# Kernel tuning notes

Measured on AMD Instinct MI355X. Metric: run time of the kernel, lower is better.

## Reference

```python
"""Hybrid YOCO-style decoder trunk: gated short-convolution layers first, then
dilated sliding-window attention layers that all read one shared K/V.

Inputs:
  x          (BATCH, SEQ, D_MODEL) float32 residual stream
  positions  (BATCH, SEQ) int32 absolute positions (rotary phases)
  per-layer weights stacked along a leading layer axis
Output:
  (BATCH, SEQ, D_MODEL) residual stream after DEPTH layers.
"""
import jax, jax.numpy as jnp
from jax import lax

D_MODEL = 1024
BATCH = 4
SEQ = 4096
DEPTH = 2

N_CONV_LAYERS = DEPTH // 2
N_ATTN_LAYERS = DEPTH - N_CONV_LAYERS
CONV_WIDTH = 3
HEAD_DIM = 64
N_HEADS = D_MODEL // HEAD_DIM
BRANCHES = ((128, 1), (512, 4), (2048, 16))
N_BRANCHES = len(BRANCHES)
Q_WIDTH = N_BRANCHES * N_HEADS * HEAD_DIM
D_FF = -(-8 * D_MODEL // (3 * 256)) * 256
ROPE_THETA = 10000.0
RMS_EPS = 1e-6
NEG_INF = -1e30


def rms_norm(x, g):
    xf = x.astype(jnp.float32)
    y = xf * lax.rsqrt(jnp.mean(xf * xf, axis=-1, keepdims=True) + RMS_EPS)
    return (y * g.astype(jnp.float32)).astype(x.dtype)


def rope(t, positions):
    half = HEAD_DIM // 2
    inv_freq = ROPE_THETA ** (-jnp.arange(half, dtype=jnp.float32) / half)
    ang = positions.astype(jnp.float32)[..., None] * inv_freq
    cos = jnp.cos(ang)[:, :, None, :]
    sin = jnp.sin(ang)[:, :, None, :]
    t1 = t[..., :half].astype(jnp.float32)
    t2 = t[..., half:].astype(jnp.float32)
    out = jnp.concatenate([t1 * cos - t2 * sin, t2 * cos + t1 * sin], axis=-1)
    return out.astype(t.dtype)


def short_conv_mixer(x, w_in, conv_w, w_out):
    b_gate, c_gate, h = jnp.split(x @ w_in, 3, axis=-1)
    u = c_gate * h
    rhs = conv_w[:, None, :].astype(u.dtype)
    conv = lax.conv_general_dilated(
        u, rhs, window_strides=(1,), padding=[(CONV_WIDTH - 1, 0)],
        dimension_numbers=("NWC", "WIO", "NWC"), feature_group_count=u.shape[-1])
    return (b_gate * conv) @ w_out


def swiglu(x, w_gate_up, w_down):
    g, u = jnp.split(x @ w_gate_up, 2, axis=-1)
    return (jax.nn.silu(g) * u) @ w_down


def dilated_branch(q, k, v, window, dilation):
    """Causal dilated window attention: query t attends to t, t-d, ..., t-window.
    q, k, v: (B, S, H, Dh) (rotary already applied). Returns o (B,S,H,Dh), lse (B,S,H) f32."""
    band = window // dilation
    B, S, H, Dh = q.shape
    chunk = dilation * band
    Sp = -(-S // chunk) * chunk
    nb = Sp // chunk
    pad = ((0, 0), (0, Sp - S), (0, 0), (0, 0))

    def to_blocks(t):
        t = jnp.pad(t, pad).reshape(B, nb, band, dilation, H, Dh)
        return t.transpose(0, 3, 4, 1, 2, 5)

    def with_prev(t):
        prev = jnp.pad(t, ((0, 0), (0, 0), (0, 0), (1, 0), (0, 0), (0, 0)))[:, :, :, :-1]
        return jnp.concatenate([prev, t], axis=4)

    qb = to_blocks(q * (HEAD_DIM ** -0.5))
    kk = with_prev(to_blocks(k))
    vv = with_prev(to_blocks(v))
    s = jnp.einsum("brhnqd,brhnkd->brhnqk", qb, kk).astype(jnp.float32)
    qi = jnp.arange(band)[:, None]
    kj = jnp.arange(2 * band)[None, :]
    dist = qi + band - kj
    in_band = (dist >= 0) & (dist <= band)
    has_prev = (kj >= band)[None] | (jnp.arange(nb)[:, None, None] > 0)
    mask = in_band[None] & has_prev
    s = jnp.where(mask, s, NEG_INF)
    m = jnp.max(s, axis=-1)
    p = jnp.exp(s - m[..., None])
    l = jnp.sum(p, axis=-1)
    o = jnp.einsum("brhnqk,brhnkd->brhnqd", p, vv.astype(jnp.float32)) / l[..., None]
    lse = m + jnp.log(l)
    o = o.transpose(0, 3, 4, 1, 2, 5).reshape(B, Sp, H, Dh)[:, :S]
    lse = lse.transpose(0, 3, 4, 1, 2).reshape(B, Sp, H)[:, :S]
    return o, lse


def dilated_attention_mixer(x, positions, k_sh, v_sh, w_q, w_o):
    B, S, _ = x.shape
    q = (x @ w_q).reshape(B, S, N_BRANCHES * N_HEADS, HEAD_DIM)
    q = rope(q, positions).reshape(B, S, N_BRANCHES, N_HEADS, HEAD_DIM)
    outs, lses = [], []
    for g, (window, dilation) in enumerate(BRANCHES):
        o, lse = dilated_branch(q[:, :, g], k_sh[:, :, g], v_sh[:, :, g], window, dilation)
        outs.append(o)
        lses.append(lse)
    wts = jax.nn.softmax(jnp.stack(lses, axis=0), axis=0)
    o = jnp.einsum("gbsh,gbshd->bshd", wts, jnp.stack(outs, axis=0))
    return o.astype(x.dtype).reshape(B, S, N_HEADS * HEAD_DIM) @ w_o


def shared_kv(h, positions, kv_norm, w_kv):
    B, S, _ = h.shape
    kv = (rms_norm(h, kv_norm) @ w_kv).reshape(B, S, 2, N_BRANCHES * N_HEADS, HEAD_DIM)
    k = rope(kv[:, :, 0], positions).reshape(B, S, N_BRANCHES, N_HEADS, HEAD_DIM)
    v = kv[:, :, 1].reshape(B, S, N_BRANCHES, N_HEADS, HEAD_DIM)
    return k, v


def setup_inputs(seed: int = 0) -> dict:
    key = jax.random.key(seed)
    ks = jax.random.split(key, 20)
    f32 = jnp.float32

    def w(k, shape, fan_in):
        return jax.random.normal(k, shape, f32) * (fan_in ** -0.5)

    def gain(k, shape):
        return 1.0 + 0.05 * jax.random.normal(k, shape, f32)

    x = jax.random.normal(ks[0], (BATCH, SEQ, D_MODEL), f32)
    offset = jax.random.randint(ks[1], (BATCH, 1), 0, 4096, dtype=jnp.int32)
    positions = offset + jnp.arange(SEQ, dtype=jnp.int32)[None, :]
    nA, nB = N_CONV_LAYERS, N_ATTN_LAYERS
    return {
        "x": x,
        "positions": positions,
        "mix_norm_pre": gain(ks[2], (DEPTH, D_MODEL)),
        "mix_norm_post": gain(ks[3], (DEPTH, D_MODEL)),
        "ffn_norm_pre": gain(ks[4], (DEPTH, D_MODEL)),
        "ffn_norm_post": gain(ks[5], (DEPTH, D_MODEL)),
        "ffn_w_gate_up": w(ks[6], (DEPTH, D_MODEL, 2 * D_FF), D_MODEL),
        "ffn_w_down": w(ks[7], (DEPTH, D_FF, D_MODEL), D_FF),
        "conv_w_in": w(ks[8], (nA, D_MODEL, 3 * D_MODEL), D_MODEL),
        "conv_w": w(ks[9], (nA, CONV_WIDTH, D_MODEL), CONV_WIDTH),
        "conv_w_out": w(ks[10], (nA, D_MODEL, D_MODEL), D_MODEL),
        "kv_norm": gain(ks[11], (D_MODEL,)),
        "w_kv": w(ks[12], (D_MODEL, 2 * Q_WIDTH), D_MODEL),
        "w_q": w(ks[13], (nB, D_MODEL, Q_WIDTH), D_MODEL),
        "w_o": w(ks[14], (nB, N_HEADS * HEAD_DIM, D_MODEL), N_HEADS * HEAD_DIM),
    }


def reference(x, positions, mix_norm_pre, mix_norm_post, ffn_norm_pre, ffn_norm_post,
              ffn_w_gate_up, ffn_w_down, conv_w_in, conv_w, conv_w_out,
              kv_norm, w_kv, w_q, w_o):
    h = x
    for layer in range(DEPTH):
        if layer == N_CONV_LAYERS:
            k_sh, v_sh = shared_kv(h, positions, kv_norm, w_kv)
        hn = rms_norm(h, mix_norm_pre[layer])
        if layer < N_CONV_LAYERS:
            y = short_conv_mixer(hn, conv_w_in[layer], conv_w[layer], conv_w_out[layer])
        else:
            j = layer - N_CONV_LAYERS
            y = dilated_attention_mixer(hn, positions, k_sh, v_sh, w_q[j], w_o[j])
        h = h + rms_norm(y, mix_norm_post[layer])
        f = swiglu(rms_norm(h, ffn_norm_pre[layer]), ffn_w_gate_up[layer], ffn_w_down[layer])
        h = h + rms_norm(f, ffn_norm_post[layer])
    return h
```

## Files before the change

### kernel.hip

```cpp
#include <hip/hip_runtime.h>
#include <cstdio>
#include <cstdint>

#ifndef MK_PER_PHASE
#define MK_PER_PHASE 1
#endif

#ifndef EN_ALL
#define EN_ALL 1
#endif
#ifndef EN_P0
#define EN_P0 EN_ALL
#endif
#ifndef EN_G1
#define EN_G1 EN_ALL
#endif
#ifndef EN_CONV
#define EN_CONV EN_ALL
#endif
#ifndef EN_GF32
#define EN_GF32 EN_ALL
#endif
#ifndef EN_ROW
#define EN_ROW EN_ALL
#endif
#ifndef EN_UP
#define EN_UP EN_ALL
#endif
#ifndef EN_KVQ
#define EN_KVQ EN_ALL
#endif
#ifndef EN_ATT
#define EN_ATT EN_ALL
#endif
#ifndef EN_MIX
#define EN_MIX EN_ALL
#endif
#define LAS __attribute__((address_space(3)))
#define GAS __attribute__((address_space(1)))
typedef unsigned short bf16_t;
typedef short bf16x8 __attribute__((ext_vector_type(8)));
typedef short s16x4 __attribute__((ext_vector_type(4)));
typedef float f32x4 __attribute__((ext_vector_type(4)));
typedef float f32x2 __attribute__((ext_vector_type(2)));
typedef float f32x16 __attribute__((ext_vector_type(16)));
typedef unsigned u32x4 __attribute__((ext_vector_type(4)));
typedef unsigned u32x2 __attribute__((ext_vector_type(2)));

constexpr int BATCH = 4, SEQ = 4096, D = 1024, M = BATCH * SEQ, DFF = 2816, NQ = 3072, NH = 16, HD = 64;
constexpr int MH = M / 2;
constexpr float RMS_EPS = 1e-6f;
constexpr float QSCALE = 0.125f * 1.4426950408889634f;

namespace pg8 {
constexpr int BM = 256, BK = 64, HALF = 128, HTB = HALF * BK * 2, STAGE_BYTES = 8 * HTB, NXCD = 8, WGM = 8;
__host__ __device__ __forceinline__ int lds_byte(int r, int c) { const int st = (r >> 4) * 2 + (c >> 5), rr = r & 15, cc = c & 31, ob = rr * 64 + cc * 2; return st * 1024 + (ob ^ (((ob >> 9) & 1) << 5)); }
__host__ __device__ __forceinline__ void stage_rc(int b, int& R, int& C) { const int st = b / 1024, sb = b % 1024, swz = sb ^ (((sb >> 9) & 1) << 5); R = (st >> 1) * 16 + swz / 64; C = (st & 1) * 32 + (swz % 64) / 2; }
__host__ __device__ __forceinline__ int perm32(int rho) { const int n = rho >> 4, i = rho & 15; return 8 * (i >> 2) + 4 * n + (i & 3); }

struct Unit { int pm, pn; };
struct Gemm { const bf16_t* A; const bf16_t* Bt; int M, N, K; };

struct StaticOrder {
    int nM, nN, nwg, G, c;
    __host__ __device__ void init(int M_, int N_, int G_, int c_) { nM = M_ / BM; nN = N_ / BM; nwg = nM * nN; G = G_; c = c_; }
    __host__ __device__ bool next(int i, Unit& u) const {
        const long L = (long)i * G + c; if (L >= nwg) return false;
        int wgid = (int)L; { const int q = nwg / NXCD, r = nwg % NXCD, xcd = wgid % NXCD, off = wgid / NXCD; wgid = (xcd < r ? xcd * (q + 1) : r * (q + 1) + (xcd - r) * q) + off; }
        const int nig = WGM * nN, gid = wgid / nig, fm = gid * WGM, gsz = (nM - fm) < WGM ? (nM - fm) : WGM;
        u.pm = fm + ((wgid % nig) % gsz); u.pn = (wgid % nig) / gsz; return true;
    }
    __device__ __forceinline__ void a_ready(const Unit&) const {}
    __device__ __forceinline__ void done(const Unit&) const {}
};

__device__ __forceinline__ unsigned cvt_pk_bf16(float lo, float hi) { unsigned r; asm volatile("v_cvt_pk_bf16_f32 %0, %1, %2" : "=v"(r) : "v"(lo), "v"(hi)); return r; }

struct EpiF32 {
    static constexpr bool PERM = false, AFTER_DRAIN = false;
    float* C; int ldc;
    __device__ __forceinline__ void operator()(const f32x4 (&acc)[2][2][4][2], const Unit& u, int wr, int wc, int fr, int fq) const {
        const int row0 = u.pm * BM + wr * 64 + fr, col0 = u.pn * BM + wc * 32 + 4 * fq;
#pragma unroll
        for (int ai = 0; ai < 2; ++ai)
#pragma unroll
            for (int m = 0; m < 4; ++m) { float* rowp = C + (size_t)(row0 + ai * HALF + m * 16) * ldc + col0;
#pragma unroll
                for (int bj = 0; bj < 2; ++bj)
#pragma unroll
                    for (int n = 0; n < 2; ++n) *(f32x4*)(rowp + bj * HALF + n * 16) = acc[ai][bj][m][n]; }
    }
};
struct EpiConvIn {
    static constexpr bool PERM = true, AFTER_DRAIN = false;
    bf16_t* Bg; bf16_t* U;
    __device__ __forceinline__ void operator()(const f32x4 (&acc)[2][2][4][2], const Unit& u, int wr, int wc, int fr, int fq) const {
        const int row0 = u.pm * BM + wr * 64 + fr;
        if (u.pn < 4) {
            const int col0 = u.pn * BM + wc * 32 + 8 * fq;
#pragma unroll
            for (int ai = 0; ai < 2; ++ai)
#pragma unroll
                for (int m = 0; m < 4; ++m) { bf16_t* rowp = Bg + (size_t)(row0 + ai * HALF + m * 16) * D + col0;
#pragma unroll
                    for (int bj = 0; bj < 2; ++bj) { const f32x4 v0 = acc[ai][bj][m][0], v1 = acc[ai][bj][m][1];
                        u32x4 w; w.x = cvt_pk_bf16(v0[0], v0[1]); w.y = cvt_pk_bf16(v0[2], v0[3]); w.z = cvt_pk_bf16(v1[0], v1[1]); w.w = cvt_pk_bf16(v1[2], v1[3]);
                        *(u32x4*)(rowp + bj * HALF) = w; } }
        } else {
            const int col0 = (u.pn - 4) * HALF + wc * 32 + 8 * fq;
#pragma unroll
            for (int ai = 0; ai < 2; ++ai)
#pragma unroll
                for (int m = 0; m < 4; ++m) { bf16_t* rowp = U + (size_t)(row0 + ai * HALF + m * 16) * D + col0;
                    const f32x4 v0 = acc[ai][0][m][0] * acc[ai][1][m][0], v1 = acc[ai][0][m][1] * acc[ai][1][m][1];
                    u32x4 w; w.x = cvt_pk_bf16(v0[0], v0[1]); w.y = cvt_pk_bf16(v0[2], v0[3]); w.z = cvt_pk_bf16(v1[0], v1[1]); w.w = cvt_pk_bf16(v1[2], v1[3]);
                    *(u32x4*)rowp = w; }
        }
    }
};
struct EpiSwiGLU {
    static constexpr bool PERM = true, AFTER_DRAIN = false;
    bf16_t* Act;
    __device__ __forceinline__ static f32x4 silu_mul(f32x4 g, f32x4 u) {
        f32x4 o;
#pragma unroll
        for (int i = 0; i < 4; ++i) { const float e = __builtin_amdgcn_exp2f(g[i] * -1.4426950408889634f); o[i] = g[i] * __builtin_amdgcn_rcpf(1.0f + e) * u[i]; }
        return o;
    }
    __device__ __forceinline__ void operator()(const f32x4 (&acc)[2][2][4][2], const Unit& u, int wr, int wc, int fr, int fq) const {
        const int row0 = u.pm * BM + wr * 64 + fr, col0 = u.pn * HALF + wc * 32 + 8 * fq;
#pragma unroll
        for (int ai = 0; ai < 2; ++ai)
#pragma unroll
            for (int m = 0; m < 4; ++m) { bf16_t* rowp = Act + (size_t)(row0 + ai * HALF + m * 16) * DFF + col0;
                const f32x4 v0 = silu_mul(acc[ai][0][m][0], acc[ai][1][m][0]), v1 = silu_mul(acc[ai][0][m][1], acc[ai][1][m][1]);
                u32x4 w; w.x = cvt_pk_bf16(v0[0], v0[1]); w.y = cvt_pk_bf16(v0[2], v0[3]); w.z = cvt_pk_bf16(v1[0], v1[1]); w.w = cvt_pk_bf16(v1[2], v1[3]);
                *(u32x4*)rowp = w; }
    }
};
struct EpiKVQ {
    static constexpr bool PERM = true, AFTER_DRAIN = false;
    bf16_t* Kb; bf16_t* Vb; bf16_t* Qb; const float* rope;
    __device__ __forceinline__ void operator()(const f32x4 (&acc)[2][2][4][2], const Unit& u, int wr, int wc, int fr, int fq) const {
        const int part = u.pn / 12, tile = u.pn - part * 12;
        const int row0 = u.pm * BM + wr * 64 + fr, col0 = (4 * tile + wc) * HD + 8 * fq;
        bf16_t* base = Kb + (size_t)part * ((size_t)MH * NQ);
#pragma unroll
        for (int ai = 0; ai < 2; ++ai)
#pragma unroll
            for (int m = 0; m < 4; ++m) { const int row = row0 + ai * HALF + m * 16; bf16_t* rowp = base + (size_t)row * NQ + col0;
                f32x4 a0 = acc[ai][0][m][0], a1 = acc[ai][0][m][1], b0 = acc[ai][1][m][0], b1 = acc[ai][1][m][1];
                if (part != 1) { const float* rp = rope + (size_t)row * 64 + 8 * fq;
                    const f32x4 c0 = *(const f32x4*)rp, c1 = *(const f32x4*)(rp + 4), s0 = *(const f32x4*)(rp + 32), s1 = *(const f32x4*)(rp + 36);
                    const f32x4 x0 = a0 * c0 - b0 * s0, x1 = a1 * c1 - b1 * s1, y0 = b0 * c0 + a0 * s0, y1 = b1 * c1 + a1 * s1;
                    a0 = x0; a1 = x1; b0 = y0; b1 = y1; }
                u32x4 w; w.x = cvt_pk_bf16(a0[0], a0[1]); w.y = cvt_pk_bf16(a0[2], a0[3]); w.z = cvt_pk_bf16(a1[0], a1[1]); w.w = cvt_pk_bf16(a1[2], a1[3]);
                *(u32x4*)rowp = w;
                w.x = cvt_pk_bf16(b0[0], b0[1]); w.y = cvt_pk_bf16(b0[2], b0[3]); w.z = cvt_pk_bf16(b1[0], b1[1]); w.w = cvt_pk_bf16(b1[2], b1[3]);
                *(u32x4*)(rowp + 32) = w; }
    }
};

template <class Epi, class Sched, bool ALIGN_EPI = false, bool SP2 = false>
__device__ __forceinline__ void gemm_phase(LAS unsigned char* lds, const Gemm g, const Sched& S, const Epi& E) {
    const int tid = threadIdx.x, wid = __builtin_amdgcn_readfirstlane(tid >> 6), lane = tid & 63, wr = wid >> 2, wc = wid & 3, fr = lane & 15, fq = lane >> 4;
    const int K = g.K, nt = K / BK;
    unsigned voffA[2], voffB[2];
#pragma unroll
    for (int i = 0; i < 2; ++i) { int R, C; stage_rc(tid * 16 + i * 8192, R, C); const int Rb = Epi::PERM ? ((R & ~31) + perm32(R & 31)) : R;
        voffA[i] = (unsigned)(R * K + C) * 2u; voffB[i] = (unsigned)(Rb * K + C) * 2u; }
    const size_t kstep = (size_t)(BK * 2);
    const size_t hstep = (size_t)HALF * K * 2;
    const size_t tstep = 2 * hstep;
    const unsigned ldsw = (unsigned)wid * 1024u;
    const int aoff = lds_byte(wr * 64 + fr, fq * 8), boff = lds_byte(wc * 32 + fr, fq * 8);
#define PG8_SA(b, h) (((b) * 2 + (h)) * HTB)
#define PG8_SB(b, h) ((4 + (b) * 2 + (h)) * HTB)
#define PG8_STAGE(bufoff, gbase, voff) do { _Pragma("unroll") for (int _i = 0; _i < 2; ++_i) \
        __builtin_amdgcn_global_load_lds((const unsigned*)((const char*)(gbase) + (voff)[_i]), (LAS unsigned*)(lds + (bufoff) + ldsw + _i * 8192), 16, 0, 0); } while (0)
#define PG8_LDA(dst, b, h) do { _Pragma("unroll") for (int m = 0; m < 4; ++m) _Pragma("unroll") for (int k = 0; k < 2; ++k) dst[m][k] = *(const LAS bf16x8*)(lds + PG8_SA(b, h) + aoff + m * 2048 + k * 1024); } while (0)
#define PG8_LDB(dst, b, h) do { _Pragma("unroll") for (int n = 0; n < 2; ++n) _Pragma("unroll") for (int k = 0; k < 2; ++k) dst[n][k] = *(const LAS bf16x8*)(lds + PG8_SB(b, h) + boff + n * 2048 + k * 1024); } while (0)
#define PG8_MMA(ai, bj, At, Bt) do { __builtin_amdgcn_s_setprio(1); _Pragma("unroll") for (int m = 0; m < 4; ++m) _Pragma("unroll") for (int n = 0; n < 2; ++n) _Pragma("unroll") for (int k = 0; k < 2; ++k) \
        acc[ai][bj][m][n] = __builtin_amdgcn_mfma_f32_16x16x32_bf16(Bt[n][k], At[m][k], acc[ai][bj][m][n], 0, 0, 0); __builtin_amdgcn_s_setprio(0); } while (0)
#define PG8_WAIT_V(n) asm volatile("s_waitcnt vmcnt(" #n ")" ::: "memory")
#define PG8_WAIT_L(n) asm volatile("s_waitcnt lgkmcnt(" #n ")" ::: "memory")
#define PG8_BAR __builtin_amdgcn_s_barrier()
#define PG8_SCHED __builtin_amdgcn_sched_barrier(0)
    Unit cur, nxt; int ui = 0;
    if (!S.next(0, cur)) return;
    f32x4 acc[2][2][4][2];
#pragma unroll
    for (int a = 0; a < 2; ++a)
#pragma unroll
        for (int b = 0; b < 2; ++b)
#pragma unroll
            for (int m = 0; m < 4; ++m)
#pragma unroll
                for (int n = 0; n < 2; ++n) acc[a][b][m][n] = (f32x4){0.f, 0.f, 0.f, 0.f};
    bf16x8 At[4][2], B0[2][2], B1[2][2];
    const char* cA = (const char*)g.A + (size_t)cur.pm * tstep; const char* cB = (const char*)g.Bt + (size_t)cur.pn * tstep;
    S.a_ready(cur);
    if constexpr (SP2) {
        PG8_STAGE(PG8_SB(0, 0), cB, voffB); PG8_STAGE(PG8_SB(0, 1), cB + hstep, voffB); PG8_STAGE(PG8_SA(0, 0), cA, voffA); PG8_STAGE(PG8_SA(0, 1), cA + hstep, voffA);
        if (wr == 1) PG8_BAR;
        PG8_WAIT_V(2); PG8_BAR;
        PG8_STAGE(PG8_SB(1, 0), cB + kstep, voffB); PG8_STAGE(PG8_SA(1, 0), cA + kstep, voffA); PG8_STAGE(PG8_SB(1, 1), cB + hstep + kstep, voffB);
        PG8_WAIT_V(6); PG8_BAR;
    } else {
        PG8_STAGE(PG8_SB(0, 0), cB, voffB); PG8_STAGE(PG8_SA(0, 0), cA, voffA); PG8_STAGE(PG8_SB(0, 1), cB + hstep, voffB); PG8_STAGE(PG8_SA(0, 1), cA + hstep, voffA);
        if (wr == 1) PG8_BAR;
        PG8_WAIT_V(4); PG8_BAR;
        PG8_STAGE(PG8_SB(1, 0), cB + kstep, voffB); PG8_STAGE(PG8_SA(1, 0), cA + kstep, voffA); PG8_STAGE(PG8_SB(1, 1), cB + hstep + kstep, voffB);
        PG8_WAIT_V(6); PG8_BAR;
    }
    for (;;) {
        const bool has_next = S.next(ui + 1, nxt);
        const char* nA = has_next ? (const char*)g.A + (size_t)nxt.pm * tstep : cA; const char* nB = has_next ? (const char*)g.Bt + (size_t)nxt.pn * tstep : cB;
        for (int t = 0; t < nt; t += 2) {
            const bool last = (t == nt - 2);
            const char* a1 = cA + (size_t)(t + 1) * kstep;
            const char* a2 = last ? nA : cA + (size_t)(t + 2) * kstep; const char* b2 = last ? nB : cB + (size_t)(t + 2) * kstep;
            const char* a3 = a2 + kstep; const char* b3 = b2 + kstep;
            if (last && has_next) S.a_ready(nxt);
            if constexpr (SP2) {
            PG8_LDB(B0, 0, 0); PG8_LDB(B1, 0, 1); PG8_SCHED; PG8_LDA(At, 0, 0); PG8_STAGE(PG8_SA(1, 1), a1 + hstep, voffA);
            PG8_WAIT_V(8); PG8_WAIT_L(0); PG8_BAR; PG8_MMA(0, 0, At, B0); PG8_MMA(0, 1, At, B1); PG8_BAR; PG8_SCHED;
            PG8_LDA(At, 0, 1); PG8_STAGE(PG8_SB(0, 0), b2, voffB); PG8_STAGE(PG8_SB(0, 1), b2 + hstep, voffB); PG8_STAGE(PG8_SA(0, 0), a2, voffA);
            PG8_WAIT_V(8); PG8_WAIT_L(0); PG8_BAR; PG8_MMA(1, 0, At, B0); PG8_MMA(1, 1, At, B1); PG8_BAR; PG8_SCHED;
            PG8_LDB(B0, 1, 0); PG8_LDB(B1, 1, 1); PG8_SCHED; PG8_LDA(At, 1, 0); PG8_STAGE(PG8_SA(0, 1), a2 + hstep, voffA);
            PG8_WAIT_V(8); PG8_WAIT_L(0); PG8_BAR; PG8_MMA(0, 0, At, B0); PG8_MMA(0, 1, At, B1); PG8_BAR; PG8_SCHED;
            PG8_LDA(At, 1, 1); PG8_STAGE(PG8_SB(1, 0), b3, voffB); PG8_STAGE(PG8_SB(1, 1), b3 + hstep, voffB); PG8_STAGE(PG8_SA(1, 0), a3, voffA);
            PG8_WAIT_V(8); PG8_WAIT_L(0); PG8_BAR; PG8_MMA(1, 0, At, B0); PG8_MMA(1, 1, At, B1); PG8_BAR; PG8_SCHED;
            } else {
            PG8_LDB(B0, 0, 0); PG8_SCHED; PG8_LDA(At, 0, 0); PG8_STAGE(PG8_SA(1, 1), a1 + hstep, voffA);
            PG8_WAIT_L(8); PG8_BAR; PG8_WAIT_L(0); PG8_MMA(0, 0, At, B0); PG8_BAR; PG8_SCHED;
            PG8_LDB(B1, 0, 1); PG8_STAGE(PG8_SB(0, 0), b2, voffB);
            PG8_BAR; PG8_WAIT_L(0); PG8_MMA(0, 1, At, B1); PG8_BAR;
            PG8_LDA(At, 0, 1); PG8_STAGE(PG8_SA(0, 0), a2, voffA);
            PG8_BAR; PG8_WAIT_L(0); PG8_MMA(1, 0, At, B0); PG8_BAR; PG8_SCHED;
            PG8_STAGE(PG8_SB(0, 1), b2 + hstep, voffB);
            PG8_WAIT_V(6); PG8_BAR; PG8_MMA(1, 1, At, B1); PG8_BAR;
            PG8_LDB(B0, 1, 0); PG8_SCHED; PG8_LDA(At, 1, 0); PG8_STAGE(PG8_SA(0, 1), a2 + hstep, voffA);
            PG8_WAIT_L(8); PG8_BAR; PG8_WAIT_L(0); PG8_MMA(0, 0, At, B0); PG8_BAR; PG8_SCHED;
            PG8_LDB(B1, 1, 1); PG8_STAGE(PG8_SB(1, 0), b3, voffB);
            PG8_BAR; PG8_WAIT_L(0); PG8_MMA(0, 1, At, B1); PG8_BAR;
            PG8_LDA(At, 1, 1); PG8_STAGE(PG8_SA(1, 0), a3, voffA);
            PG8_BAR; PG8_WAIT_L(0); PG8_MMA(1, 0, At, B0); PG8_BAR; PG8_SCHED;
            PG8_STAGE(PG8_SB(1, 1), b3 + hstep, voffB);
            PG8_WAIT_V(6); PG8_BAR; PG8_MMA(1, 1, At, B1); PG8_BAR;
            }
        }
        if constexpr (ALIGN_EPI) { if (wr == 0) PG8_BAR; }
        if constexpr (!Epi::AFTER_DRAIN) { E(acc, cur, wr, wc, fr, fq); S.done(cur); }
        if (!has_next) break;
#pragma unroll
        for (int a = 0; a < 2; ++a)
#pragma unroll
            for (int b = 0; b < 2; ++b)
#pragma unroll
                for (int m = 0; m < 4; ++m)
#pragma unroll
                    for (int n = 0; n < 2; ++n) acc[a][b][m][n] = (f32x4){0.f, 0.f, 0.f, 0.f};
        cur = nxt; cA = nA; cB = nB; ++ui;
        if constexpr (ALIGN_EPI) { if (wr == 1) PG8_BAR; }
    }
    PG8_WAIT_V(0);
    if constexpr (!ALIGN_EPI) { if (wr == 0) PG8_BAR; }
    PG8_BAR;
#undef PG8_SA
#undef PG8_SB
#undef PG8_STAGE
#undef PG8_LDA
#undef PG8_LDB
#undef PG8_MMA
#undef PG8_WAIT_V
#undef PG8_WAIT_L
#undef PG8_BAR
#undef PG8_SCHED
}
}

constexpr size_t MiB = 1u << 20;
constexpr size_t WS_CTL = 0, CTL_ZERO_BYTES = 64 * 1024;
constexpr size_t WS_ROPE = 1 * MiB;
constexpr size_t WS_WIN = 5 * MiB;
constexpr size_t WS_WOUT = 11 * MiB;
constexpr size_t WS_WGU0 = 13 * MiB;
constexpr size_t WS_WDN0 = 24 * MiB;
constexpr size_t WS_WKVQ = 24 * MiB + 5632 * 1024;
constexpr size_t WS_WO = WS_WKVQ + 18 * MiB;
constexpr size_t WS_WGU1 = WS_WO + 2 * MiB;
constexpr size_t WS_WDN1 = WS_WGU1 + 11 * MiB;
constexpr size_t WS_XN = 66 * MiB;
constexpr size_t WS_Y = 98 * MiB;
constexpr size_t WS_ACT = 162 * MiB;
constexpr size_t WS_K = 98 * MiB, WS_V = 146 * MiB, WS_Q = 194 * MiB; static_assert(WS_V - WS_K == (size_t)MH * NQ * 2 && WS_Q - WS_V == (size_t)MH * NQ * 2, "K|V|Q consecutive");
constexpr size_t WS_LSE = 250 * MiB;
constexpr size_t WS_END = 253 * MiB;
static_assert(WS_WDN1 + 5632 * 1024 == WS_XN && WS_Q + 48 * MiB <= WS_LSE && WS_ACT + (size_t)M * DFF * 2 <= WS_LSE, "d_ws map");

constexpr int RING_BYTES = 131072, MISC_OFF = RING_BYTES + 320, LDS_BYTES = 147456;
constexpr int NWAVES = 8;

#define XB_TMO      128
#define XB_XCNT(j)  (256  + 64 * (j))
#define XB_XSUB(j)  (1280 + 64 * (j))
#define XB_XGEN(j)  (2304 + 64 * (j))
#define XB_TOP      3328
#define XB_TOPGEN   3392
#define XCD_BAR_WORDS 3456
#define XB_SPIN_CAP (1u << 18)
__device__ __forceinline__ unsigned xb_ld(unsigned* p)              { return __hip_atomic_load(p, __ATOMIC_RELAXED, __HIP_MEMORY_SCOPE_AGENT); }
__device__ __forceinline__ unsigned xb_add(unsigned* p, unsigned v) { return __hip_atomic_fetch_add(p, v, __ATOMIC_RELAXED, __HIP_MEMORY_SCOPE_AGENT); }
__device__ __forceinline__ unsigned xb_xcc_id() { return (unsigned)__builtin_amdgcn_s_getreg((3 << 11) | 20) & 0xFu; }
#define XB_SPIN(cond, bar) do { unsigned _sp = 0; while (cond) { __builtin_amdgcn_s_sleep(1); \
    if ((++_sp & 255u) == 0u) { if (xb_ld(&(bar)[XB_TMO])) break; if (_sp > XB_SPIN_CAP) { atomicAdd(&(bar)[XB_TMO], 1u); break; } } } } while (0)
struct XcdBarrier { unsigned* bar; unsigned x; volatile LAS unsigned* st; };
__device__ __forceinline__ XcdBarrier xcd_barrier_post(unsigned* bar, volatile LAS unsigned* st) {
    XcdBarrier b; b.bar = bar; b.x = xb_xcc_id(); b.st = st;
    if (threadIdx.x == 0) (void)xb_add(&bar[XB_XCNT(b.x)], 1u);
    return b;
}
__device__ __forceinline__ void xcd_barrier_complete(unsigned* bar, unsigned x, unsigned& nloc, unsigned& nx) {
    const unsigned G = gridDim.x * gridDim.y * gridDim.z;
    unsigned sum, cnt, mine, sp = 0u;
    for (;;) {
        sum = 0u; cnt = 0u; mine = 0u;
#pragma unroll 1
        for (unsigned j = 0; j < 16; ++j) { const unsigned c = xb_ld(&bar[XB_XCNT(j)]); sum += c; cnt += (c > 0u) ? 1u : 0u; mine = (j == x) ? c : mine; }
        if (sum == G) break;
        __builtin_amdgcn_s_sleep(1);
        if ((++sp & 255u) == 0u) { if (xb_ld(&bar[XB_TMO])) break; if (sp > XB_SPIN_CAP) { atomicAdd(&bar[XB_TMO], 1u); break; } }
    }
    nloc = mine > 0u ? mine : 1u; nx = cnt > 0u ? cnt : 1u;
}
__device__ __forceinline__ void xcd_barrier(const XcdBarrier& b) {
    asm volatile("s_waitcnt vmcnt(0)" ::: "memory");
    __syncthreads();
    if (threadIdx.x == 0) {
        unsigned* bar = b.bar;
        __builtin_amdgcn_s_waitcnt(0);
        unsigned nloc = b.st[0], nx = b.st[1];
        if (nloc == 0u) { xcd_barrier_complete(bar, b.x, nloc, nx); b.st[0] = nloc; b.st[1] = nx; }
        const unsigned old = xb_add(&bar[XB_XSUB(b.x)], 1u);
        const unsigned gen = old / nloc;
        if (old + 1u == (gen + 1u) * nloc) {
            __builtin_amdgcn_fence(__ATOMIC_RELEASE, "agent");
            asm volatile("s_waitcnt vmcnt(0)" ::: "memory");
            const unsigned og = xb_add(&bar[XB_TOP], 1u);
            const unsigned tg = og / nx;
            if (og + 1u == (tg + 1u) * nx) xb_add(&bar[XB_TOPGEN], 1u);
            else XB_SPIN(xb_ld(&bar[XB_TOPGEN]) == tg, bar);
            __builtin_amdgcn_fence(__ATOMIC_ACQUIRE, "agent");
            xb_add(&bar[XB_XGEN(b.x)], 1u);
            asm volatile("s_waitcnt vmcnt(0)" ::: "memory");
        } else {
            XB_SPIN(xb_ld(&bar[XB_XGEN(b.x)]) == gen, bar);
            __builtin_amdgcn_fence(__ATOMIC_ACQUIRE, "agent");
            asm volatile("s_waitcnt vmcnt(0)" ::: "memory");
        }
    }
    __syncthreads();
}

__device__ __forceinline__ unsigned f2bf(float f) { unsigned u = __builtin_bit_cast(unsigned, f); return (u + 0x7fffu + ((u >> 16) & 1u)) >> 16; }
__device__ __forceinline__ unsigned pk2(float lo, float hi) { return f2bf(lo) | (f2bf(hi) << 16); }
__device__ __forceinline__ float bf_lo(unsigned w) { return __builtin_bit_cast(float, w << 16); }
__device__ __forceinline__ float bf_hi(unsigned w) { return __builtin_bit_cast(float, w & 0xffff0000u); }
__device__ __forceinline__ float wave_sum(float v) {
#pragma unroll
    for (int o = 1; o < 64; o <<= 1) v += __shfl_xor(v, o);
    return v;
}

struct Args {
    const float* x; const int* pos; const float* mix_pre; const float* mix_post; const float* ffn_pre; const float* ffn_post;
    const float* w_gu; const float* w_dn; const float* w_in; const float* conv_w; const float* w_out; const float* kv_norm; const float* w_kv; const float* w_q; const float* w_o;
    float* out; unsigned char* ws; int ph_lo, ph_hi;
};

__device__ __forceinline__ void transpose_item(const float* W, int ldw, int srccol0, int k0, const float* gain, float scale, bf16_t* WT, int K, int dstrow0, LAS float* scr, int lane) {
#pragma unroll 8
    for (int i = 0; i < 32; ++i) { const int kk = 2 * i + (lane >> 5); float v = W[(size_t)(k0 + kk) * ldw + srccol0 + (lane & 31)];
        const float gk = gain ? gain[k0 + kk] * scale : scale; scr[kk * 33 + (lane & 31)] = v * gk; }
    asm volatile("s_waitcnt lgkmcnt(0)" ::: "memory");
    const int c = lane & 7;
#pragma unroll
    for (int j = 0; j < 4; ++j) { const int n = (lane >> 3) + 8 * j; const LAS float* s = scr + (8 * c) * 33 + n;
        u32x4 o; o.x = pk2(s[0 * 33], s[1 * 33]); o.y = pk2(s[2 * 33], s[3 * 33]); o.z = pk2(s[4 * 33], s[5 * 33]); o.w = pk2(s[6 * 33], s[7 * 33]);
        *(u32x4*)(WT + (size_t)(dstrow0 + n) * K + k0 + 8 * c) = o; }
    asm volatile("s_waitcnt lgkmcnt(0)" ::: "memory");
}

template <int MODE>
__device__ __forceinline__ void row_pass(const float* base, const float* y, const float* g, float* hout, bf16_t* xn, int gw, int NGW, int lane) {
    for (int m = gw; m < M; m += NGW) {
        f32x4 v[4];
        if (MODE == 0) {
#pragma unroll
            for (int j = 0; j < 4; ++j) v[j] = ((const f32x4*)(base + (size_t)m * D))[64 * j + lane];
        } else {
            f32x4 yy[4]; float s = 0.f;
#pragma unroll
            for (int j = 0; j < 4; ++j) { yy[j] = ((const f32x4*)(y + (size_t)m * D))[64 * j + lane]; s += (yy[j].x * yy[j].x + yy[j].y * yy[j].y) + (yy[j].z * yy[j].z + yy[j].w * yy[j].w); }
            const float rs = 1.0f / sqrtf(wave_sum(s) * (1.0f / D) + RMS_EPS);
#pragma unroll
            for (int j = 0; j < 4; ++j) { const f32x4 b = ((const f32x4*)(base + (size_t)m * D))[64 * j + lane]; const f32x4 gg = ((const f32x4*)g)[64 * j + lane];
                v[j] = b + yy[j] * rs * gg; ((f32x4*)(hout + (size_t)m * D))[64 * j + lane] = v[j]; }
        }
        if (MODE != 2) {
            float s = 0.f;
#pragma unroll
            for (int j = 0; j < 4; ++j) s += (v[j].x * v[j].x + v[j].y * v[j].y) + (v[j].z * v[j].z + v[j].w * v[j].w);
            const float rs = 1.0f / sqrtf(wave_sum(s) * (1.0f / D) + RMS_EPS);
#pragma unroll
            for (int j = 0; j < 4; ++j) { u32x2 o; o.x = pk2(v[j].x * rs, v[j].y * rs); o.y = pk2(v[j].z * rs, v[j].w * rs); ((u32x2*)(xn + (size_t)m * D))[64 * j + lane] = o; }
        }
    }
}

__device__ __forceinline__ int crow(int r, int hi) { return (r & 3) + 8 * (r >> 2) + 4 * hi; }
__device__ __forceinline__ unsigned cvtpk(float lo, float hi) { typedef __bf16 bf2 __attribute__((ext_vector_type(2))); f32x2 v = {lo, hi}; bf2 b = __builtin_convertvector(v, bf2); return __builtin_bit_cast(unsigned, b); }
typedef short v4i16_t __attribute__((ext_vector_type(4)));
__device__ __forceinline__ s16x4 vtr(const LAS unsigned char* p) { return __builtin_bit_cast(s16x4, __builtin_amdgcn_ds_read_tr16_b64_v4i16((LAS v4i16_t*)p)); }

__device__ __forceinline__ void attn_wave(const bf16_t* Qb, const bf16_t* Kb, const bf16_t* Vb, bf16_t* Ob, float* lse, int rowbase, int colbase, int lsecol,
                                          int dil, int r, int P0, LAS unsigned char* wl, int lane) {
    const int r32 = lane & 31, hi = lane >> 5;
    const float NEG = -1e30f;
    bf16x8 qf[4];
    { const bf16_t* qrow = Qb + (size_t)(rowbase + r + dil * (P0 + r32)) * NQ + colbase + hi * 8;
#pragma unroll
      for (int s = 0; s < 4; ++s) qf[s] = *(const bf16x8*)(qrow + 16 * s); }
    const int kt0 = (P0 >= 128) ? 0 : (4 - (P0 >> 5));
    f32x16 st[5];
#pragma unroll
    for (int kt = 0; kt < 5; ++kt) {
        if (kt >= kt0) {
            const bf16_t* krow = Kb + (size_t)(rowbase + r + dil * (P0 - 128 + 32 * kt + r32)) * NQ + colbase + hi * 8;
            bf16x8 kf[4];
#pragma unroll
            for (int s = 0; s < 4; ++s) kf[s] = *(const bf16x8*)(krow + 16 * s);
            f32x16 a = {};
#pragma unroll
            for (int s = 0; s < 4; ++s) a = __builtin_amdgcn_mfma_f32_32x32x16_bf16(kf[s], qf[s], a, 0, 0, 0);
            st[kt] = a;
        } else {
#pragma unroll
            for (int i = 0; i < 16; ++i) st[kt][i] = NEG;
        }
    }
#pragma unroll
    for (int i = 0; i < 16; ++i) { const int kl = crow(i, hi); if (kl < r32) st[0][i] = NEG; if (kl > r32) st[4][i] = NEG; }
    float mx = NEG;
#pragma unroll
    for (int kt = 0; kt < 5; ++kt)
#pragma unroll
        for (int i = 0; i < 16; ++i) mx = fmaxf(mx, st[kt][i]);
    mx = fmaxf(mx, __shfl_xor(mx, 32));
    float l = 0.f;
#pragma unroll
    for (int kt = 0; kt < 5; ++kt)
#pragma unroll
        for (int i = 0; i < 16; ++i) { const float p = __builtin_amdgcn_exp2f(st[kt][i] - mx); st[kt][i] = p; l += p; }
    l += __shfl_xor(l, 32);
    f32x16 o[2]; o[0] = f32x16{}; o[1] = f32x16{};
    const int vrow = lane >> 1, vhalf = lane & 1;
    const LAS unsigned char* trb = wl + (4 * hi + ((lane & 15) >> 2)) * 64 + ((lane >> 4) & 1) * 32 + (lane & 3) * 8;
#pragma unroll
    for (int kt = 0; kt < 5; ++kt) {
        if (kt >= kt0) {
            const bf16_t* vsrc = Vb + (size_t)(rowbase + r + dil * (P0 - 128 + 32 * kt + vrow)) * NQ + colbase + vhalf * 32;
            const u32x4 v0 = ((const u32x4*)vsrc)[0], v1 = ((const u32x4*)vsrc)[1], v2 = ((const u32x4*)vsrc)[2], v3 = ((const u32x4*)vsrc)[3];
            LAS u32x4* vd = (LAS u32x4*)(wl + vhalf * 2048 + vrow * 64);
            vd[0] = v0; vd[1] = v1; vd[2] = v2; vd[3] = v3;
#pragma unroll
            for (int s = 0; s < 2; ++s) {
                u32x4 pw; pw.x = cvtpk(st[kt][8 * s + 0], st[kt][8 * s + 1]); pw.y = cvtpk(st[kt][8 * s + 2], st[kt][8 * s + 3]);
                pw.z = cvtpk(st[kt][8 * s + 4], st[kt][8 * s + 5]); pw.w = cvtpk(st[kt][8 * s + 6], st[kt][8 * s + 7]);
                const bf16x8 pa = __builtin_bit_cast(bf16x8, pw);
#pragma unroll
                for (int db = 0; db < 2; ++db) {
                    const s16x4 lo = vtr(trb + db * 2048 + s * 1024), hh = vtr(trb + db * 2048 + s * 1024 + 512);
                    const bf16x8 vf = (bf16x8){lo[0], lo[1], lo[2], lo[3], hh[0], hh[1], hh[2], hh[3]};
                    o[db] = __builtin_amdgcn_mfma_f32_32x32x16_bf16(pa, vf, o[db], 0, 0, 0);
                }
            }
        }
    }
    LAS float* sl = (LAS float*)(wl + 4096);
    if (hi == 0) { sl[r32] = __builtin_amdgcn_rcpf(l);
        lse[(size_t)(rowbase + r + dil * (P0 + r32)) * 48 + lsecol] = mx + __builtin_amdgcn_logf(l); }
#pragma unroll
    for (int i = 0; i < 16; ++i) { const int q = crow(i, hi); const float rl = sl[q];
        bf16_t* op = Ob + (size_t)(rowbase + r + dil * (P0 + q)) * NQ + colbase + r32;
        op[0] = (bf16_t)f2bf(o[0][i] * rl); op[32] = (bf16_t)f2bf(o[1][i] * rl); }
}

constexpr int N_PHASES = 19;
__global__ void __launch_bounds__(NWAVES * 64, 2) yoco_fwd(Args a_) {
    extern __shared__ __attribute__((aligned(16))) unsigned char lds_raw[];
    {
        LAS unsigned char* lds0 = (LAS unsigned char*)lds_raw;
        for (int u = threadIdx.x; u < (LDS_BYTES - RING_BYTES) / 4; u += NWAVES * 64) ((LAS unsigned*)(lds0 + RING_BYTES))[u] = 0u;
        __syncthreads();
        if (!MK_PER_PHASE) (void)xcd_barrier_post((unsigned*)(a_.ws + WS_CTL) + 1024, (volatile LAS unsigned*)(lds0 + MISC_OFF) + 8);
    }
    const int ph_hi = a_.ph_hi;
    for (int ph = a_.ph_lo; ph < ph_hi; ++ph) {
        Args a = a_;
        unsigned char* ws = a.ws; asm volatile("" : "+s"(ws));
        int tid = threadIdx.x; asm volatile("" : "+v"(tid));
        int G = gridDim.x, bx = blockIdx.x; asm volatile("" : "+s"(G), "+s"(bx));
        LAS unsigned char* lds = (LAS unsigned char*)lds_raw;
        const int lane = tid & 63, wave = __builtin_amdgcn_readfirstlane(tid >> 6);
        const int vcu = (G % 8 == 0) ? (bx % 8) * (G / 8) + bx / 8 : bx;
        const int gw = vcu * NWAVES + wave, NGW = G * NWAVES;
        float* rope = (float*)(ws + WS_ROPE);
        bf16_t* XN = (bf16_t*)(ws + WS_XN);
        float* Y = (float*)(ws + WS_Y);
        bf16_t* ACT = (bf16_t*)(ws + WS_ACT);
        bf16_t* Ubuf = (bf16_t*)(ws + WS_ACT);
        bf16_t* Bbuf = (bf16_t*)(ws + WS_ACT + 32 * MiB);
        float* LSE = (float*)(ws + WS_LSE);
        const int layer = ph >= 8 ? 1 : 0;
        const int half = (ph >= 11 && ph <= 13) ? 1 : 0;

        if (EN_P0 && ph == 0) {
            LAS float* scr = (LAS float*)(lds + wave * 16384);
            constexpr int I_IN = 16 * 96, I_OUT = 16 * 32, I_GU = 16 * 176, I_DN = 44 * 32, I_KVQ = 16 * 288, I_O = 16 * 32;
            constexpr int NITEMS = I_IN + I_OUT + 2 * I_GU + 2 * I_DN + I_KVQ + I_O;
            for (int it = gw; it < NITEMS; it += NGW) {
                int q = it, kb, n0, srcc, ldw, K = 1024; const float* W; const float* gain = nullptr; float scale = 1.0f; size_t wto;
                if (q < I_IN) { kb = q / 96; n0 = 32 * (q % 96);
                    if (n0 < 1024) srcc = n0; else { const int qq = n0 - 1024, j = qq >> 8, w = qq & 255; srcc = (w < 128 ? 1024 : 2048) + 128 * j + (w & 127); }
                    W = a.w_in; ldw = 3072; gain = a.mix_pre; wto = WS_WIN; }
                else if ((q -= I_IN) < I_OUT) { kb = q / 32; n0 = 32 * (q % 32); srcc = n0; W = a.w_out; ldw = 1024; wto = WS_WOUT; }
                else if ((q -= I_OUT) < 2 * I_GU) { const int ly = q / I_GU; q -= ly * I_GU; kb = q / 176; n0 = 32 * (q % 176); const int j = n0 >> 8, w = n0 & 255;
                    srcc = (w < 128 ? 0 : DFF) + 128 * j + (w & 127); W = a.w_gu + (size_t)ly * D * 2 * DFF; ldw = 2 * DFF; gain = a.ffn_pre + ly * D; wto = ly ? WS_WGU1 : WS_WGU0; }
                else if ((q -= 2 * I_GU) < 2 * I_DN) { const int ly = q / I_DN; q -= ly * I_DN; kb = q / 32; n0 = 32 * (q % 32); srcc = n0;
                    W = a.w_dn + (size_t)ly * DFF * D; ldw = 1024; K = DFF; wto = ly ? WS_WDN1 : WS_WDN0; }
                else if ((q -= 2 * I_DN) < I_KVQ) { kb = q / 288; n0 = 32 * (q % 288); const int part = n0 / NQ, rr = n0 - part * NQ, tile = rr >> 8, w = rr & 255, bj = w >> 7, hl = (w & 127) >> 5;
                    srcc = (4 * tile + hl) * HD + 32 * bj; wto = WS_WKVQ;
                    if (part == 2) { W = a.w_q; ldw = NQ; gain = a.mix_pre + D; scale = QSCALE; } else { W = a.w_kv; ldw = 2 * NQ; srcc += part * NQ; gain = a.kv_norm; } }
                else { q -= I_KVQ; kb = q / 32; n0 = 32 * (q % 32); srcc = n0; W = a.w_o; ldw = 1024; wto = WS_WO; }
                transpose_item(W, ldw, srcc, 64 * kb, gain, scale, (bf16_t*)(ws + wto), K, n0, scr, lane);
            }
            for (int e = gw * 64 + lane; e < M * 32; e += NGW * 64) {
                const int m = e >> 5, i = e & 31;
                const float inv = exp2f((float)i * -0.41524101186092033f);
                const float ang = (float)a.pos[m] * inv;
                const float kq = rintf(ang * 0.63661977236758134308f);
                float yv = fmaf(-kq, 1.57079637050628662109375f, ang);
                yv = fmaf(-kq, -4.37113900018624283e-8f, yv);
                yv = fmaf(-kq, -1.71512449851278e-15f, yv);
                const float y2 = yv * yv;
                const float sn = yv + yv * y2 * (-1.6666654611e-1f + y2 * (8.3321608736e-3f + y2 * -1.9515295891e-4f));
                const float cs = 1.0f - 0.5f * y2 + y2 * y2 * (4.166664568298827e-2f + y2 * (-1.388731625493765e-3f + y2 * 2.443315711809948e-5f));
                const int qd = ((int)kq) & 3;
                const float c = (qd == 0) ? cs : (qd == 1) ? -sn : (qd == 2) ? -cs : sn;
                const float s = (qd == 0) ? sn : (qd == 1) ? cs : (qd == 2) ? -sn : -cs;
                rope[(size_t)m * 64 + i] = c; rope[(size_t)m * 64 + 32 + i] = s;
            }
            row_pass<0>(a.x, nullptr, nullptr, nullptr, XN, gw, NGW, lane);
        } else if (EN_G1 && ph == 1) {
            pg8::Gemm g{XN, (const bf16_t*)(ws + WS_WIN), M, 3072, 1024}; pg8::StaticOrder S; S.init(M, 3072, G, bx);
            pg8::EpiConvIn E{Bbuf, Ubuf};
            pg8::gemm_phase<pg8::EpiConvIn, pg8::StaticOrder, true, true>(lds, g, S, E);
        } else if (EN_CONV && ph == 2) {
            const int c8 = tid & 127, sub = tid >> 7;
            const float* cw = a.conv_w;
            float w0[8], w1[8], w2[8];
#pragma unroll
            for (int i = 0; i < 8; ++i) { w0[i] = cw[c8 * 8 + i]; w1[i] = cw[D + c8 * 8 + i]; w2[i] = cw[2 * D + c8 * 8 + i]; }
            for (int blk = vcu; blk < M / 64; blk += G) {
                const int m0 = blk * 64 + sub * 16; const int t0 = m0 & (SEQ - 1);
                u32x4 um2 = (u32x4){0u, 0u, 0u, 0u}, um1 = (u32x4){0u, 0u, 0u, 0u};
                if (t0 >= 2) { um2 = *(const u32x4*)(Ubuf + (size_t)(m0 - 2) * D + c8 * 8); um1 = *(const u32x4*)(Ubuf + (size_t)(m0 - 1) * D + c8 * 8); }
#pragma unroll 4
                for (int rr = 0; rr < 16; ++rr) {
                    const size_t off = (size_t)(m0 + rr) * D + c8 * 8;
                    const u32x4 u0 = *(const u32x4*)(Ubuf + off); const u32x4 bb = *(const u32x4*)(Bbuf + off);
                    u32x4 o;
#pragma unroll
                    for (int k = 0; k < 4; ++k) {
                        const float cl = w0[2 * k] * bf_lo(um2[k]) + w1[2 * k] * bf_lo(um1[k]) + w2[2 * k] * bf_lo(u0[k]);
                        const float ch = w0[2 * k + 1] * bf_hi(um2[k]) + w1[2 * k + 1] * bf_hi(um1[k]) + w2[2 * k + 1] * bf_hi(u0[k]);
                        o[k] = pk2(cl * bf_lo(bb[k]), ch * bf_hi(bb[k]));
                    }
                    *(u32x4*)(XN + off) = o;
                    um2 = um1; um1 = u0;
                }
            }
        } else if (EN_GF32 && (ph == 3 || ph == 14 || ph == 6 || ph == 17)) {
            const bool dn = (ph == 6 || ph == 17);
            const bf16_t* A = dn ? ACT : XN;
            const size_t wo = (ph == 3) ? WS_WOUT : (ph == 14) ? WS_WO : (ph == 6) ? WS_WDN0 : WS_WDN1;
            pg8::Gemm g{A, (const bf16_t*)(ws + wo), M, 1024, dn ? DFF : 1024}; pg8::StaticOrder S; S.init(M, 1024, G, bx);
            pg8::EpiF32 E{Y, D};
            pg8::gemm_phase<pg8::EpiF32, pg8::StaticOrder, false, true>(lds, g, S, E);
        } else if (EN_ROW && (ph == 4 || ph == 15 || ph == 7)) {
            const float* base = (ph == 4) ? a.x : a.out;
            const float* gain = (ph == 4) ? a.mix_post : (ph == 15) ? a.mix_post + D : a.ffn_post;
            row_pass<1>(base, Y, gain, a.out, XN, gw, NGW, lane);
        } else if (EN_ROW && ph == 18) {
            row_pass<2>(a.out, Y, a.ffn_post + D, a.out, nullptr, gw, NGW, lane);
        } else if (EN_UP && (ph == 5 || ph == 16)) {
            pg8::Gemm g{XN, (const bf16_t*)(ws + (layer ? WS_WGU1 : WS_WGU0)), M, 2 * DFF, 1024}; pg8::StaticOrder S; S.init(M, 2 * DFF, G, bx);
            pg8::EpiSwiGLU E{ACT};
            pg8::gemm_phase<pg8::EpiSwiGLU, pg8::StaticOrder, true, true>(lds, g, S, E);
        } else if (EN_KVQ && (ph == 8 || ph == 11)) {
            pg8::Gemm g{XN + (size_t)half * MH * D, (const bf16_t*)(ws + WS_WKVQ), MH, 3 * NQ, 1024}; pg8::StaticOrder S; S.init(MH, 3 * NQ, G, bx);
            pg8::EpiKVQ E{(bf16_t*)(ws + WS_K), (bf16_t*)(ws + WS_V), (bf16_t*)(ws + WS_Q), rope + (size_t)half * MH * 64};
            pg8::gemm_phase<pg8::EpiKVQ, pg8::StaticOrder, true, true>(lds, g, S, E);
        } else if (EN_ATT && (ph == 9 || ph == 12)) {
            bf16_t* Kb = (bf16_t*)(ws + WS_K); bf16_t* Vb = (bf16_t*)(ws + WS_V); bf16_t* Qb = (bf16_t*)(ws + WS_Q);
            constexpr int NUNITS = 2 * 3 * NH * 16;
            LAS unsigned char* wl = lds + wave * 8192;
            for (int un = vcu; un < NUNITS; un += G) {
                const int c16 = un & 15, h = (un >> 4) & 15, gb = un >> 8, g = gb % 3, bl = gb / 3;
                const int dil = (g == 0) ? 1 : (g == 1 ? 4 : 16);
                const int Lq = SEQ / dil / 256;
                const int r = c16 / Lq, cc = c16 - r * Lq;
                attn_wave(Qb, Kb, Vb, Qb, LSE + (size_t)half * MH * 48, bl * SEQ, g * 1024 + h * HD, g * NH + h, dil, r, cc * 256 + wave * 32, wl, lane);
            }
        } else if (EN_MIX && (ph == 10 || ph == 13)) {
            const bf16_t* Qb = (const bf16_t*)(ws + WS_Q);
            for (int mm = gw; mm < MH; mm += NGW) {
                const int m = half * MH + mm; const int h = lane >> 2, dp = (lane & 3) * 16;
                const float l0 = LSE[(size_t)m * 48 + h], l1 = LSE[(size_t)m * 48 + 16 + h], l2 = LSE[(size_t)m * 48 + 32 + h];
                const float mx = fmaxf(l0, fmaxf(l1, l2));
                float w0 = __builtin_amdgcn_exp2f(l0 - mx), w1 = __builtin_amdgcn_exp2f(l1 - mx), w2 = __builtin_amdgcn_exp2f(l2 - mx);
                const float inv = 1.0f / (w0 + w1 + w2); w0 *= inv; w1 *= inv; w2 *= inv;
                const bf16_t* op = Qb + (size_t)mm * NQ + h * HD + dp;
#pragma unroll
                for (int q = 0; q < 2; ++q) {
                    const u32x4 a0 = *(const u32x4*)(op + 8 * q), a1 = *(const u32x4*)(op + 1024 + 8 * q), a2 = *(const u32x4*)(op + 2048 + 8 * q);
                    u32x4 o;
#pragma unroll
                    for (int k = 0; k < 4; ++k) o[k] = pk2(w0 * bf_lo(a0[k]) + w1 * bf_lo(a1[k]) + w2 * bf_lo(a2[k]), w0 * bf_hi(a0[k]) + w1 * bf_hi(a1[k]) + w2 * bf_hi(a2[k]));
                    *(u32x4*)(XN + (size_t)m * D + h * HD + dp + 8 * q) = o;
                }
            }
        }
        if (ph + 1 < ph_hi) { XcdBarrier bar; bar.bar = (unsigned*)(ws + WS_CTL) + 1024; bar.x = xb_xcc_id(); bar.st = (volatile LAS unsigned*)(lds + MISC_OFF) + 8; xcd_barrier(bar); }
    }
}

extern "C" void kernel_launch(void* const* d_in, const int* in_sizes, int n_in, void* d_out, int out_size, void* d_ws, size_t ws_size, hipStream_t stream) {
    static int grid = 0;
    if (grid == 0) {
        if (n_in != 15 || out_size != M * D || ws_size < WS_END) { fprintf(stderr, "kernel_launch: unexpected shapes (n_in %d, out %d, ws %zu)\n", n_in, out_size, ws_size); grid = -1; return; }
        int dev = 0, cus = 0;
        if (hipGetDevice(&dev) != hipSuccess || hipDeviceGetAttribute(&cus, hipDeviceAttributeMultiprocessorCount, dev) != hipSuccess) { grid = -1; return; }
        if (hipFuncSetAttribute((const void*)yoco_fwd, hipFuncAttributeMaxDynamicSharedMemorySize, LDS_BYTES) != hipSuccess) { fprintf(stderr, "kernel_launch: hipFuncSetAttribute failed\n"); grid = -1; return; }
        int per_cu = 0;
        (void)hipOccupancyMaxActiveBlocksPerMultiprocessor(&per_cu, (const void*)yoco_fwd, NWAVES * 64, LDS_BYTES);
        (void)hipGetLastError();
        grid = cus;
    }
    if (grid < 0) return;
    (void)hipMemsetAsync((char*)d_ws + WS_CTL, 0, CTL_ZERO_BYTES, stream);
    Args a{};
    a.x = (const float*)d_in[0]; a.pos = (const int*)d_in[1]; a.mix_pre = (const float*)d_in[2]; a.mix_post = (const float*)d_in[3];
    a.ffn_pre = (const float*)d_in[4]; a.ffn_post = (const float*)d_in[5]; a.w_gu = (const float*)d_in[6]; a.w_dn = (const float*)d_in[7];
    a.w_in = (const float*)d_in[8]; a.conv_w = (const float*)d_in[9]; a.w_out = (const float*)d_in[10]; a.kv_norm = (const float*)d_in[11];
    a.w_kv = (const float*)d_in[12]; a.w_q = (const float*)d_in[13]; a.w_o = (const float*)d_in[14];
    a.out = (float*)d_out; a.ws = (unsigned char*)d_ws;
#if MK_PER_PHASE
    for (int p = 0; p < N_PHASES; ++p) { a.ph_lo = p; a.ph_hi = p + 1; hipLaunchKernelGGL(yoco_fwd, dim3(grid), dim3(NWAVES * 64), LDS_BYTES, stream, a); }
#else
    a.ph_lo = 0; a.ph_hi = N_PHASES;
    hipLaunchKernelGGL(yoco_fwd, dim3(grid), dim3(NWAVES * 64), LDS_BYTES, stream, a);
#endif
}
```

Baseline: 1.533 ms.

## Restructure attention per branch with LDS-staged K/V and switch to single persistent launch

Switches the default from one launch per phase to a single persistent launch that uses the grid-wide XCD barrier between phases. Reorganises the KV/Q projection and attention into per-branch phases over the full sequence rather than half-batches. Attention now stages a shared K/V window in LDS with swizzling and prefetches the next unit, instead of each wave loading its own keys from global memory. It also vectorises the weight transpose, rewrites wave reductions with ds_bpermute, and remaps the workspace. This trades launch overhead and redundant global K/V traffic for dependence on the software barrier and a larger workspace footprint.

Measured after the change: 1.343 ms. 1.14x faster.

```diff
diff --git a/kernel.hip b/kernel.hip
--- a/kernel.hip
+++ b/kernel.hip
@@ -3,7 +3,7 @@
 #include <cstdint>
 
 #ifndef MK_PER_PHASE
-#define MK_PER_PHASE 1
+#define MK_PER_PHASE 0
 #endif
 
 #ifndef EN_ALL
@@ -140,15 +140,15 @@
 };
 struct EpiKVQ {
     static constexpr bool PERM = true, AFTER_DRAIN = false;
-    bf16_t* Kb; bf16_t* Vb; bf16_t* Qb; const float* rope;
+    bf16_t* Kb; int g; const float* rope;
     __device__ __forceinline__ void operator()(const f32x4 (&acc)[2][2][4][2], const Unit& u, int wr, int wc, int fr, int fq) const {
-        const int part = u.pn / 12, tile = u.pn - part * 12;
+        const int part = u.pn >> 2, tile = u.pn & 3;
         const int row0 = u.pm * BM + wr * 64 + fr, col0 = (4 * tile + wc) * HD + 8 * fq;
-        bf16_t* base = Kb + (size_t)part * ((size_t)MH * NQ);
+        bf16_t* base = Kb + (size_t)(part + (part == 2 ? g : 0)) * ((size_t)M * D);
 #pragma unroll
         for (int ai = 0; ai < 2; ++ai)
 #pragma unroll
-            for (int m = 0; m < 4; ++m) { const int row = row0 + ai * HALF + m * 16; bf16_t* rowp = base + (size_t)row * NQ + col0;
+            for (int m = 0; m < 4; ++m) { const int row = row0 + ai * HALF + m * 16; bf16_t* rowp = base + (size_t)row * D + col0;
                 f32x4 a0 = acc[ai][0][m][0], a1 = acc[ai][0][m][1], b0 = acc[ai][1][m][0], b1 = acc[ai][1][m][1];
                 if (part != 1) { const float* rp = rope + (size_t)row * 64 + 8 * fq;
                     const f32x4 c0 = *(const f32x4*)rp, c1 = *(const f32x4*)(rp + 4), s0 = *(const f32x4*)(rp + 32), s1 = *(const f32x4*)(rp + 36);
@@ -162,8 +162,8 @@
 };
 
 template <class Epi, class Sched, bool ALIGN_EPI = false, bool SP2 = false>
-__device__ __forceinline__ void gemm_phase(LAS unsigned char* lds, const Gemm g, const Sched& S, const Epi& E) {
-    const int tid = threadIdx.x, wid = __builtin_amdgcn_readfirstlane(tid >> 6), lane = tid & 63, wr = wid >> 2, wc = wid & 3, fr = lane & 15, fq = lane >> 4;
+__device__ __forceinline__ void gemm_phase(LAS unsigned char* lds, const Gemm g, const Sched& S, const Epi& E, const int tid) {
+    const int wid = __builtin_amdgcn_readfirstlane(tid >> 6), lane = tid & 63, wr = wid >> 2, wc = wid & 3, fr = lane & 15, fq = lane >> 4;
     const int K = g.K, nt = K / BK;
     unsigned voffA[2], voffB[2];
 #pragma unroll
@@ -283,21 +283,21 @@
 constexpr size_t MiB = 1u << 20;
 constexpr size_t WS_CTL = 0, CTL_ZERO_BYTES = 64 * 1024;
 constexpr size_t WS_ROPE = 1 * MiB;
-constexpr size_t WS_WIN = 5 * MiB;
-constexpr size_t WS_WOUT = 11 * MiB;
-constexpr size_t WS_WGU0 = 13 * MiB;
-constexpr size_t WS_WDN0 = 24 * MiB;
-constexpr size_t WS_WKVQ = 24 * MiB + 5632 * 1024;
-constexpr size_t WS_WO = WS_WKVQ + 18 * MiB;
-constexpr size_t WS_WGU1 = WS_WO + 2 * MiB;
-constexpr size_t WS_WDN1 = WS_WGU1 + 11 * MiB;
-constexpr size_t WS_XN = 66 * MiB;
+constexpr size_t WS_WKVQ = 5 * MiB;
+constexpr size_t WS_WO = 23 * MiB;
+constexpr size_t WS_WGU1 = 25 * MiB;
+constexpr size_t WS_WDN1 = 36 * MiB;
+constexpr size_t WS_XN = 36 * MiB + 5632 * 1024;
+constexpr size_t WS_WIN = WS_XN + 32 * MiB;
+constexpr size_t WS_WOUT = WS_WIN + 6 * MiB;
+constexpr size_t WS_WGU0 = WS_WOUT + 2 * MiB;
+constexpr size_t WS_WDN0 = WS_WGU0 + 11 * MiB;
 constexpr size_t WS_Y = 98 * MiB;
 constexpr size_t WS_ACT = 162 * MiB;
-constexpr size_t WS_K = 98 * MiB, WS_V = 146 * MiB, WS_Q = 194 * MiB; static_assert(WS_V - WS_K == (size_t)MH * NQ * 2 && WS_Q - WS_V == (size_t)MH * NQ * 2, "K|V|Q consecutive");
+constexpr size_t WS_K = 74 * MiB, WS_V = 106 * MiB, WS_QO = 138 * MiB;
 constexpr size_t WS_LSE = 250 * MiB;
 constexpr size_t WS_END = 253 * MiB;
-static_assert(WS_WDN1 + 5632 * 1024 == WS_XN && WS_Q + 48 * MiB <= WS_LSE && WS_ACT + (size_t)M * DFF * 2 <= WS_LSE, "d_ws map");
+static_assert(WS_WDN0 + 5632 * 1024 == WS_Y && WS_QO + 96 * MiB <= WS_LSE && WS_ACT + (size_t)M * DFF * 2 <= WS_LSE && WS_K >= WS_XN + 32 * MiB && WS_V - WS_K == 32 * MiB && WS_QO - WS_V == 32 * MiB, "d_ws map");
 
 constexpr int RING_BYTES = 131072, MISC_OFF = RING_BYTES + 320, LDS_BYTES = 147456;
 constexpr int NWAVES = 8;
@@ -367,11 +367,13 @@
 __device__ __forceinline__ unsigned pk2(float lo, float hi) { return f2bf(lo) | (f2bf(hi) << 16); }
 __device__ __forceinline__ float bf_lo(unsigned w) { return __builtin_bit_cast(float, w << 16); }
 __device__ __forceinline__ float bf_hi(unsigned w) { return __builtin_bit_cast(float, w & 0xffff0000u); }
-__device__ __forceinline__ float wave_sum(float v) {
-#pragma unroll
-    for (int o = 1; o < 64; o <<= 1) v += __shfl_xor(v, o);
+__device__ __forceinline__ float wave_sum(float v, int lane) {
+#pragma unroll
+    for (int o = 1; o < 64; o <<= 1) v += __builtin_bit_cast(float, __builtin_amdgcn_ds_bpermute((lane ^ o) << 2, __builtin_bit_cast(int, v)));
     return v;
 }
+__device__ __forceinline__ float xhalf_max(float v) { auto r = __builtin_amdgcn_permlane32_swap(__builtin_bit_cast(unsigned, v), __builtin_bit_cast(unsigned, v), false, false); return fmaxf(__builtin_bit_cast(float, r[0]), __builtin_bit_cast(float, r[1])); }
+__device__ __forceinline__ float xhalf_sum(float v) { auto r = __builtin_amdgcn_permlane32_swap(__builtin_bit_cast(unsigned, v), __builtin_bit_cast(unsigned, v), false, false); return __builtin_bit_cast(float, r[0]) + __builtin_bit_cast(float, r[1]); }
 
 struct Args {
     const float* x; const int* pos; const float* mix_pre; const float* mix_post; const float* ffn_pre; const float* ffn_post;
@@ -379,16 +381,30 @@
     float* out; unsigned char* ws; int ph_lo, ph_hi;
 };
 
-__device__ __forceinline__ void transpose_item(const float* W, int ldw, int srccol0, int k0, const float* gain, float scale, bf16_t* WT, int K, int dstrow0, LAS float* scr, int lane) {
-#pragma unroll 8
-    for (int i = 0; i < 32; ++i) { const int kk = 2 * i + (lane >> 5); float v = W[(size_t)(k0 + kk) * ldw + srccol0 + (lane & 31)];
-        const float gk = gain ? gain[k0 + kk] * scale : scale; scr[kk * 33 + (lane & 31)] = v * gk; }
+__device__ __forceinline__ void transpose_item(const float* W, int ldw, int src0, int hstride, int k0, const float* gain, float scale, bf16_t* WT, int K, int n0, LAS unsigned char* scr, int lane) {
+    const int q = lane >> 4, c = lane & 15;
+    const float* wp = W + (size_t)(k0 + 16 * q) * ldw + src0 + (c >> 3) * hstride + (c & 7) * 4;
+    f32x4 v[16];
+#pragma unroll
+    for (int j = 0; j < 16; ++j) v[j] = *(const f32x4*)(wp + (size_t)j * ldw);
+    f32x4 gv[4];
+#pragma unroll
+    for (int j = 0; j < 4; ++j) gv[j] = gain ? *(const f32x4*)(gain + k0 + 16 * q + 4 * j) * scale : (f32x4){scale, scale, scale, scale};
+#pragma unroll
+    for (int j = 0; j < 16; ++j) v[j] = v[j] * gv[j >> 2][j & 3];
+#pragma unroll
+    for (int i = 0; i < 4; ++i) {
+        u32x4 lo, hi;
+        lo.x = pk2(v[0][i], v[1][i]); lo.y = pk2(v[2][i], v[3][i]); lo.z = pk2(v[4][i], v[5][i]); lo.w = pk2(v[6][i], v[7][i]);
+        hi.x = pk2(v[8][i], v[9][i]); hi.y = pk2(v[10][i], v[11][i]); hi.z = pk2(v[12][i], v[13][i]); hi.w = pk2(v[14][i], v[15][i]);
+        LAS u32x4* d = (LAS u32x4*)(scr + (4 * c + i) * 144 + 32 * q);
+        d[0] = lo; d[1] = hi;
+    }
     asm volatile("s_waitcnt lgkmcnt(0)" ::: "memory");
-    const int c = lane & 7;
-#pragma unroll
-    for (int j = 0; j < 4; ++j) { const int n = (lane >> 3) + 8 * j; const LAS float* s = scr + (8 * c) * 33 + n;
-        u32x4 o; o.x = pk2(s[0 * 33], s[1 * 33]); o.y = pk2(s[2 * 33], s[3 * 33]); o.z = pk2(s[4 * 33], s[5 * 33]); o.w = pk2(s[6 * 33], s[7 * 33]);
-        *(u32x4*)(WT + (size_t)(dstrow0 + n) * K + k0 + 8 * c) = o; }
+#pragma unroll
+    for (int it = 0; it < 8; ++it) { const int n = (lane >> 3) + 8 * it, ch = lane & 7;
+        const u32x4 o = *(const LAS u32x4*)(scr + n * 144 + 16 * ch);
+        *(u32x4*)(WT + (size_t)(n0 + n) * K + k0 + 8 * ch) = o; }
     asm volatile("s_waitcnt lgkmcnt(0)" ::: "memory");
 }
 
@@ -403,7 +419,7 @@
             f32x4 yy[4]; float s = 0.f;
 #pragma unroll
             for (int j = 0; j < 4; ++j) { yy[j] = ((const f32x4*)(y + (size_t)m * D))[64 * j + lane]; s += (yy[j].x * yy[j].x + yy[j].y * yy[j].y) + (yy[j].z * yy[j].z + yy[j].w * yy[j].w); }
-            const float rs = 1.0f / sqrtf(wave_sum(s) * (1.0f / D) + RMS_EPS);
+            const float rs = 1.0f / sqrtf(wave_sum(s, lane) * (1.0f / D) + RMS_EPS);
 #pragma unroll
             for (int j = 0; j < 4; ++j) { const f32x4 b = ((const f32x4*)(base + (size_t)m * D))[64 * j + lane]; const f32x4 gg = ((const f32x4*)g)[64 * j + lane];
                 v[j] = b + yy[j] * rs * gg; ((f32x4*)(hout + (size_t)m * D))[64 * j + lane] = v[j]; }
@@ -412,7 +428,7 @@
             float s = 0.f;
 #pragma unroll
             for (int j = 0; j < 4; ++j) s += (v[j].x * v[j].x + v[j].y * v[j].y) + (v[j].z * v[j].z + v[j].w * v[j].w);
-            const float rs = 1.0f / sqrtf(wave_sum(s) * (1.0f / D) + RMS_EPS);
+            const float rs = 1.0f / sqrtf(wave_sum(s, lane) * (1.0f / D) + RMS_EPS);
 #pragma unroll
             for (int j = 0; j < 4; ++j) { u32x2 o; o.x = pk2(v[j].x * rs, v[j].y * rs); o.y = pk2(v[j].z * rs, v[j].w * rs); ((u32x2*)(xn + (size_t)m * D))[64 * j + lane] = o; }
         }
@@ -424,80 +440,108 @@
 typedef short v4i16_t __attribute__((ext_vector_type(4)));
 __device__ __forceinline__ s16x4 vtr(const LAS unsigned char* p) { return __builtin_bit_cast(s16x4, __builtin_amdgcn_ds_read_tr16_b64_v4i16((LAS v4i16_t*)p)); }
 
-__device__ __forceinline__ void attn_wave(const bf16_t* Qb, const bf16_t* Kb, const bf16_t* Vb, bf16_t* Ob, float* lse, int rowbase, int colbase, int lsecol,
-                                          int dil, int r, int P0, LAS unsigned char* wl, int lane) {
-    const int r32 = lane & 31, hi = lane >> 5;
+constexpr int ATT_VOFF = 384 * 128, ATT_OST = 2 * 384 * 128, ATT_SL = RING_BYTES + 1024;
+struct AttUnit { int rowbase, col, lsecol, r, cc; };
+__device__ __forceinline__ AttUnit att_decode(int un, int g, int dil) {
+    AttUnit u; const int c16 = un & 15, h = (un >> 4) & 15, b = un >> 8; const int Lq = SEQ / dil / 256;
+    u.r = c16 / Lq; u.cc = c16 - u.r * Lq; u.rowbase = b * SEQ; u.col = h * HD; u.lsecol = g * NH + h; return u;
+}
+__device__ __forceinline__ void attn_branch(const bf16_t* Kb, const bf16_t* Vb, bf16_t* QOb, float* lse, int g, int vcu, int G, LAS unsigned char* lds, int tid) {
+    const int lane = tid & 63, wave = __builtin_amdgcn_readfirstlane(tid >> 6), r32 = lane & 31, hi = lane >> 5;
+    const int dil = (g == 0) ? 1 : (g == 1 ? 4 : 16);
+    constexpr int NUNITS = BATCH * NH * 16;
     const float NEG = -1e30f;
-    bf16x8 qf[4];
-    { const bf16_t* qrow = Qb + (size_t)(rowbase + r + dil * (P0 + r32)) * NQ + colbase + hi * 8;
-#pragma unroll
-      for (int s = 0; s < 4; ++s) qf[s] = *(const bf16x8*)(qrow + 16 * s); }
-    const int kt0 = (P0 >= 128) ? 0 : (4 - (P0 >> 5));
-    f32x16 st[5];
-#pragma unroll
-    for (int kt = 0; kt < 5; ++kt) {
-        if (kt >= kt0) {
-            const bf16_t* krow = Kb + (size_t)(rowbase + r + dil * (P0 - 128 + 32 * kt + r32)) * NQ + colbase + hi * 8;
-            bf16x8 kf[4];
-#pragma unroll
-            for (int s = 0; s < 4; ++s) kf[s] = *(const bf16x8*)(krow + 16 * s);
-            f32x16 a = {};
-#pragma unroll
-            for (int s = 0; s < 4; ++s) a = __builtin_amdgcn_mfma_f32_32x32x16_bf16(kf[s], qf[s], a, 0, 0, 0);
-            st[kt] = a;
-        } else {
-#pragma unroll
-            for (int i = 0; i < 16; ++i) st[kt][i] = NEG;
-        }
-    }
-#pragma unroll
-    for (int i = 0; i < 16; ++i) { const int kl = crow(i, hi); if (kl < r32) st[0][i] = NEG; if (kl > r32) st[4][i] = NEG; }
-    float mx = NEG;
-#pragma unroll
-    for (int kt = 0; kt < 5; ++kt)
-#pragma unroll
-        for (int i = 0; i < 16; ++i) mx = fmaxf(mx, st[kt][i]);
-    mx = fmaxf(mx, __shfl_xor(mx, 32));
-    float l = 0.f;
-#pragma unroll
-    for (int kt = 0; kt < 5; ++kt)
-#pragma unroll
-        for (int i = 0; i < 16; ++i) { const float p = __builtin_amdgcn_exp2f(st[kt][i] - mx); st[kt][i] = p; l += p; }
-    l += __shfl_xor(l, 32);
-    f32x16 o[2]; o[0] = f32x16{}; o[1] = f32x16{};
-    const int vrow = lane >> 1, vhalf = lane & 1;
-    const LAS unsigned char* trb = wl + (4 * hi + ((lane & 15) >> 2)) * 64 + ((lane >> 4) & 1) * 32 + (lane & 3) * 8;
-#pragma unroll
-    for (int kt = 0; kt < 5; ++kt) {
-        if (kt >= kt0) {
-            const bf16_t* vsrc = Vb + (size_t)(rowbase + r + dil * (P0 - 128 + 32 * kt + vrow)) * NQ + colbase + vhalf * 32;
-            const u32x4 v0 = ((const u32x4*)vsrc)[0], v1 = ((const u32x4*)vsrc)[1], v2 = ((const u32x4*)vsrc)[2], v3 = ((const u32x4*)vsrc)[3];
-            LAS u32x4* vd = (LAS u32x4*)(wl + vhalf * 2048 + vrow * 64);
-            vd[0] = v0; vd[1] = v1; vd[2] = v2; vd[3] = v3;
-#pragma unroll
-            for (int s = 0; s < 2; ++s) {
-                u32x4 pw; pw.x = cvtpk(st[kt][8 * s + 0], st[kt][8 * s + 1]); pw.y = cvtpk(st[kt][8 * s + 2], st[kt][8 * s + 3]);
-                pw.z = cvtpk(st[kt][8 * s + 4], st[kt][8 * s + 5]); pw.w = cvtpk(st[kt][8 * s + 6], st[kt][8 * s + 7]);
-                const bf16x8 pa = __builtin_bit_cast(bf16x8, pw);
-#pragma unroll
-                for (int db = 0; db < 2; ++db) {
-                    const s16x4 lo = vtr(trb + db * 2048 + s * 1024), hh = vtr(trb + db * 2048 + s * 1024 + 512);
-                    const bf16x8 vf = (bf16x8){lo[0], lo[1], lo[2], lo[3], hh[0], hh[1], hh[2], hh[3]};
-                    o[db] = __builtin_amdgcn_mfma_f32_32x32x16_bf16(pa, vf, o[db], 0, 0, 0);
+    const int skey = tid >> 3, sch = tid & 7;
+    u32x4 pk[6], pv[6];
+#define ATT_ISSUE(U) do { _Pragma("unroll") for (int it = 0; it < 6; ++it) { const int Pk = 256 * (U).cc - 128 + 64 * it + skey; \
+        if (Pk >= 0) { const size_t off = (size_t)((U).rowbase + (U).r + dil * Pk) * D + (U).col + sch * 8; pk[it] = *(const u32x4*)(Kb + off); pv[it] = *(const u32x4*)(Vb + off); } } } while (0)
+#define ATT_WRITE() do { _Pragma("unroll") for (int it = 0; it < 6; ++it) { const int key = 64 * it + skey; \
+        *(LAS u32x4*)(lds + key * 128 + ((sch ^ ((key >> 1) & 7)) << 4)) = pk[it]; \
+        *(LAS u32x4*)(lds + ATT_VOFF + (sch >> 2) * (384 * 64) + key * 64 + ((sch & 3) << 4)) = pv[it]; } } while (0)
+    int un = vcu;
+    if (un >= NUNITS) return;
+    AttUnit cur = att_decode(un, g, dil);
+    ATT_ISSUE(cur); ATT_WRITE();
+    __syncthreads();
+    for (;;) {
+        const int nun = un + G; const bool has_next = nun < NUNITS;
+        AttUnit nxt = cur; if (has_next) { nxt = att_decode(nun, g, dil); ATT_ISSUE(nxt); }
+        const int P0 = 256 * cur.cc + 32 * wave;
+        bf16x8 qf[4];
+        { const bf16_t* qrow = QOb + (size_t)(cur.rowbase + cur.r + dil * (P0 + r32)) * D + cur.col + hi * 8;
+#pragma unroll
+          for (int s = 0; s < 4; ++s) qf[s] = *(const bf16x8*)(qrow + 16 * s); }
+        const int kt0 = (P0 >= 128) ? 0 : (4 - (P0 >> 5));
+        f32x16 st[5];
+#pragma unroll
+        for (int kt = 0; kt < 5; ++kt) {
+            if (kt >= kt0) {
+                const int key = 32 * wave + 32 * kt + r32; const LAS unsigned char* kp = lds + key * 128; const int sw = (key >> 1) & 7;
+                f32x16 acc = {};
+#pragma unroll
+                for (int s = 0; s < 4; ++s) { const bf16x8 kf = *(const LAS bf16x8*)(kp + (((2 * s + hi) ^ sw) << 4)); acc = __builtin_amdgcn_mfma_f32_32x32x16_bf16(kf, qf[s], acc, 0, 0, 0); }
+                st[kt] = acc;
+            } else {
+#pragma unroll
+                for (int i = 0; i < 16; ++i) st[kt][i] = NEG;
+            }
+        }
+#pragma unroll
+        for (int i = 0; i < 16; ++i) { const int kl = crow(i, hi); if (kl < r32) st[0][i] = NEG; if (kl > r32) st[4][i] = NEG; }
+        float mx = NEG;
+#pragma unroll
+        for (int kt = 0; kt < 5; ++kt)
+#pragma unroll
+            for (int i = 0; i < 16; ++i) mx = fmaxf(mx, st[kt][i]);
+        mx = fmaxf(mx, __shfl_xor(mx, 32));
+        float l = 0.f;
+#pragma unroll
+        for (int kt = 0; kt < 5; ++kt)
+#pragma unroll
+            for (int i = 0; i < 16; ++i) { const float p = __builtin_amdgcn_exp2f(st[kt][i] - mx); st[kt][i] = p; l += p; }
+        l += __shfl_xor(l, 32);
+        f32x16 o[2]; o[0] = f32x16{}; o[1] = f32x16{};
+        const LAS unsigned char* trb = lds + ATT_VOFF + (32 * wave + 4 * hi + ((lane & 15) >> 2)) * 64 + ((lane >> 4) & 1) * 32 + (lane & 3) * 8;
+#pragma unroll
+        for (int kt = 0; kt < 5; ++kt) {
+            if (kt >= kt0) {
+#pragma unroll
+                for (int s = 0; s < 2; ++s) {
+                    u32x4 pw; pw.x = cvtpk(st[kt][8 * s + 0], st[kt][8 * s + 1]); pw.y = cvtpk(st[kt][8 * s + 2], st[kt][8 * s + 3]);
+                    pw.z = cvtpk(st[kt][8 * s + 4], st[kt][8 * s + 5]); pw.w = cvtpk(st[kt][8 * s + 6], st[kt][8 * s + 7]);
+                    const bf16x8 pa = __builtin_bit_cast(bf16x8, pw);
+#pragma unroll
+                    for (int db = 0; db < 2; ++db) {
+                        const LAS unsigned char* tp = trb + db * (384 * 64) + kt * 2048 + s * 1024;
+                        const s16x4 lo = vtr(tp), hh = vtr(tp + 512);
+                        const bf16x8 vf = (bf16x8){lo[0], lo[1], lo[2], lo[3], hh[0], hh[1], hh[2], hh[3]};
+                        o[db] = __builtin_amdgcn_mfma_f32_32x32x16_bf16(pa, vf, o[db], 0, 0, 0);
+                    }
                 }
             }
         }
-    }
-    LAS float* sl = (LAS float*)(wl + 4096);
-    if (hi == 0) { sl[r32] = __builtin_amdgcn_rcpf(l);
-        lse[(size_t)(rowbase + r + dil * (P0 + r32)) * 48 + lsecol] = mx + __builtin_amdgcn_logf(l); }
-#pragma unroll
-    for (int i = 0; i < 16; ++i) { const int q = crow(i, hi); const float rl = sl[q];
-        bf16_t* op = Ob + (size_t)(rowbase + r + dil * (P0 + q)) * NQ + colbase + r32;
-        op[0] = (bf16_t)f2bf(o[0][i] * rl); op[32] = (bf16_t)f2bf(o[1][i] * rl); }
-}
-
-constexpr int N_PHASES = 19;
+        LAS float* sl = (LAS float*)(lds + ATT_SL + wave * 256);
+        if (hi == 0) { sl[r32] = __builtin_amdgcn_rcpf(l);
+            lse[(size_t)(cur.rowbase + cur.r + dil * (P0 + r32)) * 48 + cur.lsecol] = mx + __builtin_amdgcn_logf(l); }
+        LAS bf16_t* stg = (LAS bf16_t*)(lds + ATT_OST + wave * 4096);
+#pragma unroll
+        for (int i = 0; i < 16; ++i) { const int q = crow(i, hi); const float rl = sl[q];
+            stg[q * 64 + r32] = (bf16_t)f2bf(o[0][i] * rl); stg[q * 64 + 32 + r32] = (bf16_t)f2bf(o[1][i] * rl); }
+#pragma unroll
+        for (int it = 0; it < 4; ++it) { const int row = it * 8 + (lane >> 3), ch = lane & 7;
+            const u32x4 v = *(const LAS u32x4*)(stg + row * 64 + ch * 8);
+            *(u32x4*)(QOb + (size_t)(cur.rowbase + cur.r + dil * (P0 + row)) * D + cur.col + ch * 8) = v; }
+        if (!has_next) break;
+        __syncthreads();
+        ATT_WRITE();
+        __syncthreads();
+        cur = nxt; un = nun;
+    }
+#undef ATT_ISSUE
+#undef ATT_WRITE
+}
+
+constexpr int N_PHASES = 20;
 __global__ void __launch_bounds__(NWAVES * 64, 2) yoco_fwd(Args a_) {
     extern __shared__ __attribute__((aligned(16))) unsigned char lds_raw[];
     {
@@ -508,7 +552,10 @@
     }
     const int ph_hi = a_.ph_hi;
     for (int ph = a_.ph_lo; ph < ph_hi; ++ph) {
-        Args a = a_;
+        const __attribute__((address_space(4))) Args* ap = (const __attribute__((address_space(4))) Args*)__builtin_amdgcn_kernarg_segment_ptr(); asm volatile("" : "+s"(ap));
+        Args a;
+        a.x = ap->x; a.pos = ap->pos; a.mix_pre = ap->mix_pre; a.mix_post = ap->mix_post; a.ffn_pre = ap->ffn_pre; a.ffn_post = ap->ffn_post; a.w_gu = ap->w_gu; a.w_dn = ap->w_dn;
+        a.w_in = ap->w_in; a.conv_w = ap->conv_w; a.w_out = ap->w_out; a.kv_norm = ap->kv_norm; a.w_kv = ap->w_kv; a.w_q = ap->w_q; a.w_o = ap->w_o; a.out = ap->out; a.ws = ap->ws;
         unsigned char* ws = a.ws; asm volatile("" : "+s"(ws));
         int tid = threadIdx.x; asm volatile("" : "+v"(tid));
         int G = gridDim.x, bx = blockIdx.x; asm volatile("" : "+s"(G), "+s"(bx));
@@ -524,27 +571,27 @@
         bf16_t* Bbuf = (bf16_t*)(ws + WS_ACT + 32 * MiB);
         float* LSE = (float*)(ws + WS_LSE);
         const int layer = ph >= 8 ? 1 : 0;
-        const int half = (ph >= 11 && ph <= 13) ? 1 : 0;
+        const int g = (ph - 8) >> 1;
 
         if (EN_P0 && ph == 0) {
-            LAS float* scr = (LAS float*)(lds + wave * 16384);
-            constexpr int I_IN = 16 * 96, I_OUT = 16 * 32, I_GU = 16 * 176, I_DN = 44 * 32, I_KVQ = 16 * 288, I_O = 16 * 32;
+            LAS unsigned char* scr = lds + wave * 16384;
+            constexpr int I_IN = 16 * 48, I_OUT = 16 * 16, I_GU = 16 * 88, I_DN = 44 * 16, I_KVQ = 16 * 144, I_O = 16 * 16;
             constexpr int NITEMS = I_IN + I_OUT + 2 * I_GU + 2 * I_DN + I_KVQ + I_O;
             for (int it = gw; it < NITEMS; it += NGW) {
-                int q = it, kb, n0, srcc, ldw, K = 1024; const float* W; const float* gain = nullptr; float scale = 1.0f; size_t wto;
-                if (q < I_IN) { kb = q / 96; n0 = 32 * (q % 96);
+                int q = it, kb, n0, srcc, ldw, K = 1024, hs = 32; const float* W; const float* gain = nullptr; float scale = 1.0f; size_t wto;
+                if (q < I_IN) { kb = q / 48; n0 = 64 * (q % 48);
                     if (n0 < 1024) srcc = n0; else { const int qq = n0 - 1024, j = qq >> 8, w = qq & 255; srcc = (w < 128 ? 1024 : 2048) + 128 * j + (w & 127); }
                     W = a.w_in; ldw = 3072; gain = a.mix_pre; wto = WS_WIN; }
-                else if ((q -= I_IN) < I_OUT) { kb = q / 32; n0 = 32 * (q % 32); srcc = n0; W = a.w_out; ldw = 1024; wto = WS_WOUT; }
-                else if ((q -= I_OUT) < 2 * I_GU) { const int ly = q / I_GU; q -= ly * I_GU; kb = q / 176; n0 = 32 * (q % 176); const int j = n0 >> 8, w = n0 & 255;
+                else if ((q -= I_IN) < I_OUT) { kb = q / 16; n0 = 64 * (q % 16); srcc = n0; W = a.w_out; ldw = 1024; wto = WS_WOUT; }
+                else if ((q -= I_OUT) < 2 * I_GU) { const int ly = q / I_GU; q -= ly * I_GU; kb = q / 88; n0 = 64 * (q % 88); const int j = n0 >> 8, w = n0 & 255;
                     srcc = (w < 128 ? 0 : DFF) + 128 * j + (w & 127); W = a.w_gu + (size_t)ly * D * 2 * DFF; ldw = 2 * DFF; gain = a.ffn_pre + ly * D; wto = ly ? WS_WGU1 : WS_WGU0; }
-                else if ((q -= 2 * I_GU) < 2 * I_DN) { const int ly = q / I_DN; q -= ly * I_DN; kb = q / 32; n0 = 32 * (q % 32); srcc = n0;
+                else if ((q -= 2 * I_GU) < 2 * I_DN) { const int ly = q / I_DN; q -= ly * I_DN; kb = q / 16; n0 = 64 * (q % 16); srcc = n0;
                     W = a.w_dn + (size_t)ly * DFF * D; ldw = 1024; K = DFF; wto = ly ? WS_WDN1 : WS_WDN0; }
-                else if ((q -= 2 * I_DN) < I_KVQ) { kb = q / 288; n0 = 32 * (q % 288); const int part = n0 / NQ, rr = n0 - part * NQ, tile = rr >> 8, w = rr & 255, bj = w >> 7, hl = (w & 127) >> 5;
-                    srcc = (4 * tile + hl) * HD + 32 * bj; wto = WS_WKVQ;
+                else if ((q -= 2 * I_DN) < I_KVQ) { kb = q / 144; n0 = 64 * (q % 144); const int gg = n0 / NQ, rr = n0 - gg * NQ, part = rr >> 10, tile = (rr >> 8) & 3, w = rr & 255, bj = w >> 7, hl = (w & 127) >> 5;
+                    srcc = (gg * NH + 4 * tile + hl) * HD + 32 * bj; hs = 64; wto = WS_WKVQ;
                     if (part == 2) { W = a.w_q; ldw = NQ; gain = a.mix_pre + D; scale = QSCALE; } else { W = a.w_kv; ldw = 2 * NQ; srcc += part * NQ; gain = a.kv_norm; } }
-                else { q -= I_KVQ; kb = q / 32; n0 = 32 * (q % 32); srcc = n0; W = a.w_o; ldw = 1024; wto = WS_WO; }
-                transpose_item(W, ldw, srcc, 64 * kb, gain, scale, (bf16_t*)(ws + wto), K, n0, scr, lane);
+                else { q -= I_KVQ; kb = q / 16; n0 = 64 * (q % 16); srcc = n0; W = a.w_o; ldw = 1024; wto = WS_WO; }
+                transpose_item(W, ldw, srcc, hs, 64 * kb, gain, scale, (bf16_t*)(ws + wto), K, n0, scr, lane);
             }
             for (int e = gw * 64 + lane; e < M * 32; e += NGW * 64) {
                 const int m = e >> 5, i = e & 31;
@@ -566,7 +613,7 @@
         } else if (EN_G1 && ph == 1) {
             pg8::Gemm g{XN, (const bf16_t*)(ws + WS_WIN), M, 3072, 1024}; pg8::StaticOrder S; S.init(M, 3072, G, bx);
             pg8::EpiConvIn E{Bbuf, Ubuf};
-            pg8::gemm_phase<pg8::EpiConvIn, pg8::StaticOrder, true, true>(lds, g, S, E);
+            pg8::gemm_phase<pg8::EpiConvIn, pg8::StaticOrder, true, true>(lds, g, S, E, tid);
         } else if (EN_CONV && ph == 2) {
             const int c8 = tid & 127, sub = tid >> 7;
             const float* cw = a.conv_w;
@@ -592,50 +639,41 @@
                     um2 = um1; um1 = u0;
                 }
             }
-        } else if (EN_GF32 && (ph == 3 || ph == 14 || ph == 6 || ph == 17)) {
-            const bool dn = (ph == 6 || ph == 17);
+        } else if (EN_GF32 && (ph == 3 || ph == 15 || ph == 6 || ph == 18)) {
+            const bool dn = (ph == 6 || ph == 18);
             const bf16_t* A = dn ? ACT : XN;
-            const size_t wo = (ph == 3) ? WS_WOUT : (ph == 14) ? WS_WO : (ph == 6) ? WS_WDN0 : WS_WDN1;
+            const size_t wo = (ph == 3) ? WS_WOUT : (ph == 15) ? WS_WO : (ph == 6) ? WS_WDN0 : WS_WDN1;
             pg8::Gemm g{A, (const bf16_t*)(ws + wo), M, 1024, dn ? DFF : 1024}; pg8::StaticOrder S; S.init(M, 1024, G, bx);
             pg8::EpiF32 E{Y, D};
-            pg8::gemm_phase<pg8::EpiF32, pg8::StaticOrder, false, true>(lds, g, S, E);
-        } else if (EN_ROW && (ph == 4 || ph == 15 || ph == 7)) {
+            pg8::gemm_phase<pg8::EpiF32, pg8::StaticOrder, false, true>(lds, g, S, E, tid);
+        } else if (EN_ROW && (ph == 4 || ph == 16 || ph == 7)) {
             const float* base = (ph == 4) ? a.x : a.out;
-            const float* gain = (ph == 4) ? a.mix_post : (ph == 15) ? a.mix_post + D : a.ffn_post;
+            const float* gain = (ph == 4) ? a.mix_post : (ph == 16) ? a.mix_post + D : a.ffn_post;
             row_pass<1>(base, Y, gain, a.out, XN, gw, NGW, lane);
-        } else if (EN_ROW && ph == 18) {
+        } else if (EN_ROW && ph == 19) {
             row_pass<2>(a.out, Y, a.ffn_post + D, a.out, nullptr, gw, NGW, lane);
-        } else if (EN_UP && (ph == 5 || ph == 16)) {
+        } else if (EN_UP && (ph == 5 || ph == 17)) {
             pg8::Gemm g{XN, (const bf16_t*)(ws + (layer ? WS_WGU1 : WS_WGU0)), M, 2 * DFF, 1024}; pg8::StaticOrder S; S.init(M, 2 * DFF, G, bx);
             pg8::EpiSwiGLU E{ACT};
-            pg8::gemm_phase<pg8::EpiSwiGLU, pg8::StaticOrder, true, true>(lds, g, S, E);
-        } else if (EN_KVQ && (ph == 8 || ph == 11)) {
-            pg8::Gemm g{XN + (size_t)half * MH * D, (const bf16_t*)(ws + WS_WKVQ), MH, 3 * NQ, 1024}; pg8::StaticOrder S; S.init(MH, 3 * NQ, G, bx);
-            pg8::EpiKVQ E{(bf16_t*)(ws + WS_K), (bf16_t*)(ws + WS_V), (bf16_t*)(ws + WS_Q), rope + (size_t)half * MH * 64};
-            pg8::gemm_phase<pg8::EpiKVQ, pg8::StaticOrder, true, true>(lds, g, S, E);
-        } else if (EN_ATT && (ph == 9 || ph == 12)) {
-            bf16_t* Kb = (bf16_t*)(ws + WS_K); bf16_t* Vb = (bf16_t*)(ws + WS_V); bf16_t* Qb = (bf16_t*)(ws + WS_Q);
-            constexpr int NUNITS = 2 * 3 * NH * 16;
-            LAS unsigned char* wl = lds + wave * 8192;
-            for (int un = vcu; un < NUNITS; un += G) {
-                const int c16 = un & 15, h = (un >> 4) & 15, gb = un >> 8, g = gb % 3, bl = gb / 3;
-                const int dil = (g == 0) ? 1 : (g == 1 ? 4 : 16);
-                const int Lq = SEQ / dil / 256;
-                const int r = c16 / Lq, cc = c16 - r * Lq;
-                attn_wave(Qb, Kb, Vb, Qb, LSE + (size_t)half * MH * 48, bl * SEQ, g * 1024 + h * HD, g * NH + h, dil, r, cc * 256 + wave * 32, wl, lane);
-            }
-        } else if (EN_MIX && (ph == 10 || ph == 13)) {
-            const bf16_t* Qb = (const bf16_t*)(ws + WS_Q);
-            for (int mm = gw; mm < MH; mm += NGW) {
-                const int m = half * MH + mm; const int h = lane >> 2, dp = (lane & 3) * 16;
+            pg8::gemm_phase<pg8::EpiSwiGLU, pg8::StaticOrder, true, true>(lds, g, S, E, tid);
+        } else if (EN_KVQ && (ph == 8 || ph == 10 || ph == 12)) {
+            pg8::Gemm gm{XN, (const bf16_t*)(ws + WS_WKVQ) + (size_t)g * NQ * D, M, NQ, 1024}; pg8::StaticOrder S; S.init(M, NQ, G, bx);
+            pg8::EpiKVQ E{(bf16_t*)(ws + WS_K), g, rope};
+            pg8::gemm_phase<pg8::EpiKVQ, pg8::StaticOrder, true, true>(lds, gm, S, E, tid);
+        } else if (EN_ATT && (ph == 9 || ph == 11 || ph == 13)) {
+            attn_branch((const bf16_t*)(ws + WS_K), (const bf16_t*)(ws + WS_V), (bf16_t*)(ws + WS_QO) + (size_t)g * M * D, LSE, g, vcu, G, lds, tid);
+        } else if (EN_MIX && ph == 14) {
+            const bf16_t* QO = (const bf16_t*)(ws + WS_QO);
+            for (int m = gw; m < M; m += NGW) {
+                const int h = lane >> 2, dp = (lane & 3) * 16;
                 const float l0 = LSE[(size_t)m * 48 + h], l1 = LSE[(size_t)m * 48 + 16 + h], l2 = LSE[(size_t)m * 48 + 32 + h];
                 const float mx = fmaxf(l0, fmaxf(l1, l2));
                 float w0 = __builtin_amdgcn_exp2f(l0 - mx), w1 = __builtin_amdgcn_exp2f(l1 - mx), w2 = __builtin_amdgcn_exp2f(l2 - mx);
                 const float inv = 1.0f / (w0 + w1 + w2); w0 *= inv; w1 *= inv; w2 *= inv;
-                const bf16_t* op = Qb + (size_t)mm * NQ + h * HD + dp;
+                const bf16_t* op = QO + (size_t)m * D + h * HD + dp;
 #pragma unroll
                 for (int q = 0; q < 2; ++q) {
-                    const u32x4 a0 = *(const u32x4*)(op + 8 * q), a1 = *(const u32x4*)(op + 1024 + 8 * q), a2 = *(const u32x4*)(op + 2048 + 8 * q);
+                    const u32x4 a0 = *(const u32x4*)(op + 8 * q), a1 = *(const u32x4*)(op + (size_t)M * D + 8 * q), a2 = *(const u32x4*)(op + 2 * (size_t)M * D + 8 * q);
                     u32x4 o;
 #pragma unroll
                     for (int k = 0; k < 4; ++k) o[k] = pk2(w0 * bf_lo(a0[k]) + w1 * bf_lo(a1[k]) + w2 * bf_lo(a2[k]), w0 * bf_hi(a0[k]) + w1 * bf_hi(a1[k]) + w2 * bf_hi(a2[k]));
@@ -668,7 +706,16 @@
     a.w_kv = (const float*)d_in[12]; a.w_q = (const float*)d_in[13]; a.w_o = (const float*)d_in[14];
     a.out = (float*)d_out; a.ws = (unsigned char*)d_ws;
 #if MK_PER_PHASE
-    for (int p = 0; p < N_PHASES; ++p) { a.ph_lo = p; a.ph_hi = p + 1; hipLaunchKernelGGL(yoco_fwd, dim3(grid), dim3(NWAVES * 64), LDS_BYTES, stream, a); }
+#ifndef REPEAT_MASK
+#define REPEAT_MASK 0
+#endif
+    for (int p = 0; p < N_PHASES; ++p) {
+        a.ph_lo = p; a.ph_hi = p + 1; hipLaunchKernelGGL(yoco_fwd, dim3(grid), dim3(NWAVES * 64), LDS_BYTES, stream, a);
+        if ((REPEAT_MASK >> p) & 1) for (int rep = 0; rep < 2; ++rep) {
+            if (p == 9 || p == 12) { a.ph_lo = p - 1; a.ph_hi = p; hipLaunchKernelGGL(yoco_fwd, dim3(grid), dim3(NWAVES * 64), LDS_BYTES, stream, a); a.ph_lo = p; a.ph_hi = p + 1; }
+            hipLaunchKernelGGL(yoco_fwd, dim3(grid), dim3(NWAVES * 64), LDS_BYTES, stream, a);
+        }
+    }
 #else
     a.ph_lo = 0; a.ph_hi = N_PHASES;
     hipLaunchKernelGGL(yoco_fwd, dim3(grid), dim3(NWAVES * 64), LDS_BYTES, stream, a);
```
